# Performance work log

Hardware: AMD Instinct MI355X
Metric: run time of the kernel (lower is better)

## Reference

```python
"""Hybrid decoder trunk: parallel gated token mixers (causal multi-scale pooling + RG-LRU recurrence), then a squared-ReLU MLP.

Inputs:
  x            (BATCH, SEQ, D_MODEL) float32 residual-stream input
  meta_tokens  (N_META, D_MODEL) learned meta tokens prepended to every sequence
  per-layer parameters stacked along a leading DEPTH axis, plus a final RMSNorm gain.
Output:
  (BATCH, SEQ, D_MODEL): final-normed hidden states of the real tokens (meta tokens dropped).
"""
import jax, jax.numpy as jnp
from jax import lax

D_MODEL = 2048
BATCH = 2
SEQ = 4096
DEPTH = 1

N_META = 16
POOL_WIDTH = D_MODEL
POOL_WINDOWS = (2, 4, 8, 16)
POOL_GROUPS = len(POOL_WINDOWS)
POOL_GROUP_DIM = POOL_WIDTH // POOL_GROUPS
LRU_WIDTH = D_MODEL
LRU_HEAD_DIM = 256
LRU_HEADS = LRU_WIDTH // LRU_HEAD_DIM
CONV_WIDTH = 4
LRU_C = 8.0
D_FF = 4 * D_MODEL
NORM_EPS = 1e-6
IN_SPLITS = (POOL_WIDTH,
             POOL_WIDTH + LRU_WIDTH,
             POOL_WIDTH + 2 * LRU_WIDTH,
             POOL_WIDTH + 2 * LRU_WIDTH + D_MODEL)
IN_COLS = POOL_WIDTH + 2 * LRU_WIDTH + 2 * D_MODEL


def rmsnorm(x, g):
    xf = x.astype(jnp.float32)
    y = xf * lax.rsqrt(jnp.mean(xf * xf, axis=-1, keepdims=True) + NORM_EPS)
    return (y * g.astype(jnp.float32)).astype(x.dtype)


def causal_window_mean(v, w):
    """Mean over positions max(0, t-w+1)..t via cumulative sums. v: (B,T,C) float32."""
    T = v.shape[1]
    c = lax.cumsum(v, axis=1)
    c_shift = jnp.pad(c, ((0, 0), (w, 0), (0, 0)))[:, :T]
    cnt = jnp.minimum(jnp.arange(1, T + 1), w).astype(jnp.float32)
    return (c - c_shift) / cnt[None, :, None]


def pool_mixer(v, pool_w, pool_scale):
    """Multi-scale causal pooling: per group (window mean - token), per-group linear map, per-channel scale."""
    B, T, _ = v.shape
    vf = v.astype(jnp.float32)
    diffs = []
    for g, w in enumerate(POOL_WINDOWS):
        vg = vf[..., g * POOL_GROUP_DIM:(g + 1) * POOL_GROUP_DIM]
        diffs.append(causal_window_mean(vg, w) - vg)
    d = jnp.stack(diffs, axis=2)
    y = jnp.einsum('btgc,gcd->btgd', d, pool_w.astype(jnp.float32))
    y = y.reshape(B, T, POOL_WIDTH) * pool_scale.astype(jnp.float32)
    return y.astype(v.dtype)


def causal_depthwise_conv(x, w, b):
    """x: (B,T,C), w: (CONV_WIDTH, C); y_t = sum_k w[k] x_{t-CONV_WIDTH+1+k} + b."""
    y = lax.conv_general_dilated(
        x, w[:, None, :].astype(x.dtype), window_strides=(1,),
        padding=((CONV_WIDTH - 1, 0),),
        dimension_numbers=('NWC', 'WIO', 'NWC'),
        feature_group_count=x.shape[-1])
    return y + b.astype(x.dtype)


def rg_lru(xc, gate_a_w, gate_a_b, gate_x_w, gate_x_b, lam):
    """Real-gated linear recurrent unit over positions. xc: (B,T,LRU_WIDTH)."""
    B, T, W = xc.shape
    xf = xc.astype(jnp.float32)
    xh = xf.reshape(B, T, LRU_HEADS, LRU_HEAD_DIM)
    r = jax.nn.sigmoid(jnp.einsum('bthi,hij->bthj', xh, gate_a_w.astype(jnp.float32))
                       + gate_a_b.astype(jnp.float32)).reshape(B, T, W)
    i = jax.nn.sigmoid(jnp.einsum('bthi,hij->bthj', xh, gate_x_w.astype(jnp.float32))
                       + gate_x_b.astype(jnp.float32)).reshape(B, T, W)
    log_a = -LRU_C * r * jax.nn.softplus(-lam.astype(jnp.float32))
    a = jnp.exp(log_a)
    mult = jnp.sqrt(-jnp.expm1(2.0 * log_a))
    bt = mult * (i * xf)

    def combine(left, right):
        a1, b1 = left
        a2, b2 = right
        return a1 * a2, a2 * b1 + b2

    _, h = lax.associative_scan(combine, (a, bt), axis=1)
    return h.astype(xc.dtype)


def setup_inputs(seed: int = 0) -> dict:
    key = jax.random.key(seed)
    ks = jax.random.split(key, 20)
    f32 = jnp.float32
    x = jax.random.normal(ks[0], (BATCH, SEQ, D_MODEL), f32)
    meta_tokens = jax.random.normal(ks[1], (N_META, D_MODEL), f32)
    norm1_g = 1.0 + 0.02 * jax.random.normal(ks[2], (DEPTH, D_MODEL), f32)
    w_in = jax.random.normal(ks[3], (DEPTH, D_MODEL, IN_COLS), f32) * D_MODEL ** -0.5
    pool_w = jax.random.normal(ks[4], (DEPTH, POOL_GROUPS, POOL_GROUP_DIM, POOL_GROUP_DIM), f32) * POOL_GROUP_DIM ** -0.5
    pool_scale = 1.0 + 0.02 * jax.random.normal(ks[5], (DEPTH, POOL_WIDTH), f32)
    conv_w = jax.random.normal(ks[6], (DEPTH, CONV_WIDTH, LRU_WIDTH), f32) * CONV_WIDTH ** -0.5
    conv_b = 0.01 * jax.random.normal(ks[7], (DEPTH, LRU_WIDTH), f32)
    gate_a_w = jax.random.normal(ks[8], (DEPTH, LRU_HEADS, LRU_HEAD_DIM, LRU_HEAD_DIM), f32) * LRU_HEAD_DIM ** -0.5
    gate_a_b = 0.01 * jax.random.normal(ks[9], (DEPTH, LRU_HEADS, LRU_HEAD_DIM), f32)
    gate_x_w = jax.random.normal(ks[10], (DEPTH, LRU_HEADS, LRU_HEAD_DIM, LRU_HEAD_DIM), f32) * LRU_HEAD_DIM ** -0.5
    gate_x_b = 0.01 * jax.random.normal(ks[11], (DEPTH, LRU_HEADS, LRU_HEAD_DIM), f32)
    u = jax.random.uniform(ks[12], (DEPTH, LRU_WIDTH), f32, minval=0.9, maxval=0.999)
    s = u ** (1.0 / LRU_C)
    lru_lambda = jnp.log(s) - jnp.log1p(-s)
    w_out = jax.random.normal(ks[13], (DEPTH, D_MODEL, D_MODEL), f32) * D_MODEL ** -0.5
    norm2_g = 1.0 + 0.02 * jax.random.normal(ks[14], (DEPTH, D_MODEL), f32)
    mlp_w1 = jax.random.normal(ks[15], (DEPTH, D_MODEL, D_FF), f32) * D_MODEL ** -0.5
    mlp_w2 = jax.random.normal(ks[16], (DEPTH, D_FF, D_MODEL), f32) * D_FF ** -0.5
    final_g = 1.0 + 0.02 * jax.random.normal(ks[17], (D_MODEL,), f32)
    return {"x": x, "meta_tokens": meta_tokens, "norm1_g": norm1_g, "w_in": w_in,
            "pool_w": pool_w, "pool_scale": pool_scale, "conv_w": conv_w, "conv_b": conv_b,
            "gate_a_w": gate_a_w, "gate_a_b": gate_a_b, "gate_x_w": gate_x_w, "gate_x_b": gate_x_b,
            "lru_lambda": lru_lambda, "w_out": w_out, "norm2_g": norm2_g,
            "mlp_w1": mlp_w1, "mlp_w2": mlp_w2, "final_g": final_g}


def reference(x, meta_tokens, norm1_g, w_in, pool_w, pool_scale, conv_w, conv_b,
              gate_a_w, gate_a_b, gate_x_w, gate_x_b, lru_lambda, w_out, norm2_g,
              mlp_w1, mlp_w2, final_g):
    B = x.shape[0]
    meta = jnp.broadcast_to(meta_tokens[None].astype(x.dtype), (B, N_META, x.shape[-1]))
    h = jnp.concatenate([meta, x], axis=1)
    for l in range(DEPTH):
        u = rmsnorm(h, norm1_g[l])
        proj = u @ w_in[l]
        v_pool, v_lru, v_gelu, g_pool, g_lru = jnp.split(proj, IN_SPLITS, axis=-1)
        pool_out = pool_mixer(v_pool, pool_w[l], pool_scale[l])
        xc = causal_depthwise_conv(v_lru, conv_w[l], conv_b[l])
        lru_out = rg_lru(xc, gate_a_w[l], gate_a_b[l], gate_x_w[l], gate_x_b[l],
                         lru_lambda[l]) * jax.nn.gelu(v_gelu)
        merged = jax.nn.sigmoid(g_pool) * pool_out + jax.nn.sigmoid(g_lru) * lru_out
        h = h + merged @ w_out[l]
        u2 = rmsnorm(h, norm2_g[l])
        h = h + jnp.square(jax.nn.relu(u2 @ mlp_w1[l])) @ mlp_w2[l]
    out = rmsnorm(h, final_g)
    return out[:, N_META:]
```

## Files before the change

kernel.hip:

```cpp
#include <hip/hip_runtime.h>
#include <cstdio>
#include <cstdint>

#ifndef MK_N_LAUNCHES
#define MK_N_LAUNCHES 1
#endif
#ifndef MK_SIMPLE_GEMM
#define MK_SIMPLE_GEMM 0
#endif

namespace pg8 {
#define PG8_LAS __attribute__((address_space(3)))
typedef unsigned short bf16_t;
typedef short bf16x8 __attribute__((ext_vector_type(8)));
typedef float f32x4 __attribute__((ext_vector_type(4)));
typedef unsigned u32x4 __attribute__((ext_vector_type(4)));
typedef unsigned u32x2 __attribute__((ext_vector_type(2)));
constexpr int BM = 256, BK = 64, HALF = 128, HTB = HALF * BK * 2  , STAGE_BYTES = 8 * HTB, NXCD = 8, WGM = 8;

__host__ __device__ __forceinline__ int lds_byte(int r, int c) { const int st = (r >> 4) * 2 + (c >> 5), rr = r & 15, cc = c & 31, ob = rr * 64 + cc * 2; return st * 1024 + (ob ^ (((ob >> 9) & 1) << 5)); }
__host__ __device__ __forceinline__ void stage_rc(int b, int& R, int& C) { const int st = b / 1024, sb = b % 1024, swz = sb ^ (((sb >> 9) & 1) << 5); R = (st >> 1) * 16 + swz / 64; C = (st & 1) * 32 + (swz % 64) / 2; }
__host__ __device__ __forceinline__ int perm32(int rho) { const int n = rho >> 4, i = rho & 15; return 8 * (i >> 2) + 4 * n + (i & 3); }

__device__ __forceinline__ int tid_opaque() { int t = (int)threadIdx.x; asm volatile("" : "+v"(t)); return t; }
struct Unit { int pm, pn; };
struct Gemm { const bf16_t* A; const bf16_t* Bt; int lda, K, tpg; };

struct StaticOrder {
    int nM, nN, nwg, G, c;
    __host__ __device__ void init(int M, int N, int G_, int c_) { nM = M / BM; nN = N / BM; nwg = nM * nN; G = G_; c = c_; }
    __host__ __device__ bool next(int i, Unit& u) const {
        const long L = (long)i * G + c; if (L >= nwg) return false;
        int wgid = (int)L; { const int q = nwg / NXCD, r = nwg % NXCD, xcd = wgid % NXCD, off = wgid / NXCD; wgid = (xcd < r ? xcd * (q + 1) : r * (q + 1) + (xcd - r) * q) + off; }
        const int nig = WGM * nN, gid = wgid / nig, fm = gid * WGM, gsz = (nM - fm) < WGM ? (nM - fm) : WGM;
        u.pm = fm + ((wgid % nig) % gsz); u.pn = (wgid % nig) / gsz; return true;
    }
    __device__ __forceinline__ void a_ready(const Unit&) const {}
    __device__ __forceinline__ void done(const Unit&) const {}
};

__device__ __forceinline__ unsigned cvt_pk_bf16(float lo, float hi) { unsigned r; asm volatile("v_cvt_pk_bf16_f32 %0, %1, %2" : "=v"(r) : "v"(lo), "v"(hi)); return r; }

template <class Epi, class Sched, bool ALIGN_EPI = false, bool SP2 = false>
__device__ __forceinline__ void gemm_phase(PG8_LAS unsigned char* lds, const Gemm g, const Sched& S, const Epi& E) {
    const int tid = tid_opaque(), wid = __builtin_amdgcn_readfirstlane(tid >> 6), lane = tid & 63, wr = wid >> 2, wc = wid & 3, fr = lane & 15, fq = lane >> 4;
    const int K = g.K, nt = K / BK, lda = g.lda;
    unsigned voffA[2], voffB[2];
#pragma unroll
    for (int i = 0; i < 2; ++i) { int R, C; stage_rc(tid * 16 + i * 8192, R, C); const int Rb = Epi::PERM ? ((R & ~31) + perm32(R & 31)) : R;
        voffA[i] = (unsigned)(R * lda + C) * 2u; voffB[i] = (unsigned)(Rb * K + C) * 2u; }
    const size_t kstep = (size_t)(BK * 2);
    const size_t hstepA = (size_t)HALF * lda * 2, hstepB = (size_t)HALF * K * 2;
    const size_t tstepA = 2 * hstepA, tstepB = 2 * hstepB;
    const unsigned ldsw = (unsigned)wid * 1024u;
    const int aoff = lds_byte(wr * 64 + fr, fq * 8), boff = lds_byte(wc * 32 + fr, fq * 8);
#define PG8_SA(b, h) (((b) * 2 + (h)) * HTB)
#define PG8_SB(b, h) ((4 + (b) * 2 + (h)) * HTB)
#define PG8_STAGE(bufoff, gbase, voff) do { _Pragma("unroll") for (int _i = 0; _i < 2; ++_i) \
        __builtin_amdgcn_global_load_lds((const unsigned*)((const char*)(gbase) + (voff)[_i]), (PG8_LAS unsigned*)(lds + (bufoff) + ldsw + _i * 8192), 16, 0, 0); } while (0)
#define PG8_LDA(dst, b, h) do { _Pragma("unroll") for (int m = 0; m < 4; ++m) _Pragma("unroll") for (int k = 0; k < 2; ++k) dst[m][k] = *(const PG8_LAS bf16x8*)(lds + PG8_SA(b, h) + aoff + m * 2048 + k * 1024); } while (0)
#define PG8_LDB(dst, b, h) do { _Pragma("unroll") for (int n = 0; n < 2; ++n) _Pragma("unroll") for (int k = 0; k < 2; ++k) dst[n][k] = *(const PG8_LAS bf16x8*)(lds + PG8_SB(b, h) + boff + n * 2048 + k * 1024); } while (0)
#define PG8_MMA(ai, bj, At, Bt) do { __builtin_amdgcn_s_setprio(1); _Pragma("unroll") for (int m = 0; m < 4; ++m) _Pragma("unroll") for (int n = 0; n < 2; ++n) _Pragma("unroll") for (int k = 0; k < 2; ++k) \
        acc[ai][bj][m][n] = __builtin_amdgcn_mfma_f32_16x16x32_bf16(Bt[n][k], At[m][k], acc[ai][bj][m][n], 0, 0, 0); __builtin_amdgcn_s_setprio(0); } while (0)
#define PG8_WAIT_V(n) asm volatile("s_waitcnt vmcnt(" #n ")" ::: "memory")
#define PG8_WAIT_L(n) asm volatile("s_waitcnt lgkmcnt(" #n ")" ::: "memory")
#define PG8_BAR __builtin_amdgcn_s_barrier()
#define PG8_SCHED __builtin_amdgcn_sched_barrier(0)
    Unit cur, nxt; int ui = 0;
    if (!S.next(0, cur)) return;
    f32x4 acc[2][2][4][2];
#pragma unroll
    for (int a = 0; a < 2; ++a)
#pragma unroll
        for (int b = 0; b < 2; ++b)
#pragma unroll
            for (int m = 0; m < 4; ++m)
#pragma unroll
                for (int n = 0; n < 2; ++n) acc[a][b][m][n] = (f32x4){0.f, 0.f, 0.f, 0.f};
    bf16x8 At[4][2], B0[2][2], B1[2][2];
    const char* cA = (const char*)g.A + (size_t)cur.pm * tstepA + (size_t)(cur.pn / g.tpg) * K * 2; const char* cB = (const char*)g.Bt + (size_t)cur.pn * tstepB;
    S.a_ready(cur);
    if constexpr (SP2) {
        PG8_STAGE(PG8_SB(0, 0), cB, voffB); PG8_STAGE(PG8_SB(0, 1), cB + hstepB, voffB); PG8_STAGE(PG8_SA(0, 0), cA, voffA); PG8_STAGE(PG8_SA(0, 1), cA + hstepA, voffA);
        if (wr == 1) PG8_BAR;
        PG8_WAIT_V(2); PG8_BAR;
        PG8_STAGE(PG8_SB(1, 0), cB + kstep, voffB); PG8_STAGE(PG8_SA(1, 0), cA + kstep, voffA); PG8_STAGE(PG8_SB(1, 1), cB + hstepB + kstep, voffB);
        PG8_WAIT_V(6); PG8_BAR;
    } else {
        PG8_STAGE(PG8_SB(0, 0), cB, voffB); PG8_STAGE(PG8_SA(0, 0), cA, voffA); PG8_STAGE(PG8_SB(0, 1), cB + hstepB, voffB); PG8_STAGE(PG8_SA(0, 1), cA + hstepA, voffA);
        if (wr == 1) PG8_BAR;
        PG8_WAIT_V(4); PG8_BAR;
        PG8_STAGE(PG8_SB(1, 0), cB + kstep, voffB); PG8_STAGE(PG8_SA(1, 0), cA + kstep, voffA); PG8_STAGE(PG8_SB(1, 1), cB + hstepB + kstep, voffB);
        PG8_WAIT_V(6); PG8_BAR;
    }
    for (;;) {
        const bool has_next = S.next(ui + 1, nxt);
        const char* nA = has_next ? (const char*)g.A + (size_t)nxt.pm * tstepA + (size_t)(nxt.pn / g.tpg) * K * 2 : cA; const char* nB = has_next ? (const char*)g.Bt + (size_t)nxt.pn * tstepB : cB;
        for (int t = 0; t < nt; t += 2) {
            const bool last = (t == nt - 2);
            const char* a1 = cA + (size_t)(t + 1) * kstep;
            const char* a2 = last ? nA : cA + (size_t)(t + 2) * kstep; const char* b2 = last ? nB : cB + (size_t)(t + 2) * kstep;
            const char* a3 = a2 + kstep; const char* b3 = b2 + kstep;
            if (last && has_next) S.a_ready(nxt);
            if constexpr (SP2) {
            PG8_LDB(B0, 0, 0); PG8_LDB(B1, 0, 1); PG8_SCHED; PG8_LDA(At, 0, 0); PG8_STAGE(PG8_SA(1, 1), a1 + hstepA, voffA);
            PG8_WAIT_V(8); PG8_WAIT_L(0); PG8_BAR; PG8_MMA(0, 0, At, B0); PG8_MMA(0, 1, At, B1); PG8_BAR; PG8_SCHED;
            PG8_LDA(At, 0, 1); PG8_STAGE(PG8_SB(0, 0), b2, voffB); PG8_STAGE(PG8_SB(0, 1), b2 + hstepB, voffB); PG8_STAGE(PG8_SA(0, 0), a2, voffA);
            PG8_WAIT_V(8); PG8_WAIT_L(0); PG8_BAR; PG8_MMA(1, 0, At, B0); PG8_MMA(1, 1, At, B1); PG8_BAR; PG8_SCHED;
            PG8_LDB(B0, 1, 0); PG8_LDB(B1, 1, 1); PG8_SCHED; PG8_LDA(At, 1, 0); PG8_STAGE(PG8_SA(0, 1), a2 + hstepA, voffA);
            PG8_WAIT_V(8); PG8_WAIT_L(0); PG8_BAR; PG8_MMA(0, 0, At, B0); PG8_MMA(0, 1, At, B1); PG8_BAR; PG8_SCHED;
            PG8_LDA(At, 1, 1); PG8_STAGE(PG8_SB(1, 0), b3, voffB); PG8_STAGE(PG8_SB(1, 1), b3 + hstepB, voffB); PG8_STAGE(PG8_SA(1, 0), a3, voffA);
            PG8_WAIT_V(8); PG8_WAIT_L(0); PG8_BAR; PG8_MMA(1, 0, At, B0); PG8_MMA(1, 1, At, B1); PG8_BAR; PG8_SCHED;
            } else {
            PG8_LDB(B0, 0, 0); PG8_SCHED; PG8_LDA(At, 0, 0); PG8_STAGE(PG8_SA(1, 1), a1 + hstepA, voffA);
            PG8_WAIT_L(8); PG8_BAR; PG8_WAIT_L(0); PG8_MMA(0, 0, At, B0); PG8_BAR; PG8_SCHED;
            PG8_LDB(B1, 0, 1); PG8_STAGE(PG8_SB(0, 0), b2, voffB);
            PG8_BAR; PG8_WAIT_L(0); PG8_MMA(0, 1, At, B1); PG8_BAR;
            PG8_LDA(At, 0, 1); PG8_STAGE(PG8_SA(0, 0), a2, voffA);
            PG8_BAR; PG8_WAIT_L(0); PG8_MMA(1, 0, At, B0); PG8_BAR; PG8_SCHED;
            PG8_STAGE(PG8_SB(0, 1), b2 + hstepB, voffB);
            PG8_WAIT_V(6); PG8_BAR; PG8_MMA(1, 1, At, B1); PG8_BAR;
            PG8_LDB(B0, 1, 0); PG8_SCHED; PG8_LDA(At, 1, 0); PG8_STAGE(PG8_SA(0, 1), a2 + hstepA, voffA);
            PG8_WAIT_L(8); PG8_BAR; PG8_WAIT_L(0); PG8_MMA(0, 0, At, B0); PG8_BAR; PG8_SCHED;
            PG8_LDB(B1, 1, 1); PG8_STAGE(PG8_SB(1, 0), b3, voffB);
            PG8_BAR; PG8_WAIT_L(0); PG8_MMA(0, 1, At, B1); PG8_BAR;
            PG8_LDA(At, 1, 1); PG8_STAGE(PG8_SA(1, 0), a3, voffA);
            PG8_BAR; PG8_WAIT_L(0); PG8_MMA(1, 0, At, B0); PG8_BAR; PG8_SCHED;
            PG8_STAGE(PG8_SB(1, 1), b3 + hstepB, voffB);
            PG8_WAIT_V(6); PG8_BAR; PG8_MMA(1, 1, At, B1); PG8_BAR;
            }
        }
        if constexpr (ALIGN_EPI) { if (wr == 0) PG8_BAR; }
        E(acc, cur, wr, wc, fr, fq); S.done(cur);
        if (!has_next) break;
#pragma unroll
        for (int a = 0; a < 2; ++a)
#pragma unroll
            for (int b = 0; b < 2; ++b)
#pragma unroll
                for (int m = 0; m < 4; ++m)
#pragma unroll
                    for (int n = 0; n < 2; ++n) acc[a][b][m][n] = (f32x4){0.f, 0.f, 0.f, 0.f};
        cur = nxt; cA = nA; cB = nB; ++ui;
        if constexpr (ALIGN_EPI) { if (wr == 1) PG8_BAR; }
    }
    PG8_WAIT_V(0);
    if constexpr (!ALIGN_EPI) { if (wr == 0) PG8_BAR; }
    PG8_BAR;
#undef PG8_SA
#undef PG8_SB
#undef PG8_STAGE
#undef PG8_LDA
#undef PG8_LDB
#undef PG8_MMA
#undef PG8_WAIT_V
#undef PG8_WAIT_L
#undef PG8_BAR
#undef PG8_SCHED
}

template <class Epi, class Sched>
__device__ __forceinline__ void gemm_simple(const Gemm g, const Sched& S, const Epi& E) {
    const int tid = tid_opaque(), wid = __builtin_amdgcn_readfirstlane(tid >> 6), lane = tid & 63, wr = wid >> 2, wc = wid & 3, fr = lane & 15, fq = lane >> 4;
    Unit cur;
    for (int ui = 0; S.next(ui, cur); ++ui) {
        f32x4 acc[2][2][4][2];
#pragma unroll
        for (int a = 0; a < 2; ++a)
#pragma unroll
            for (int b = 0; b < 2; ++b)
#pragma unroll
                for (int m = 0; m < 4; ++m)
#pragma unroll
                    for (int n = 0; n < 2; ++n) acc[a][b][m][n] = (f32x4){0.f, 0.f, 0.f, 0.f};
        const bf16_t* Ab = g.A + (size_t)cur.pm * 256 * g.lda + (size_t)(cur.pn / g.tpg) * g.K;
        const bf16_t* Bb = g.Bt + (size_t)cur.pn * 256 * g.K;
        for (int k0 = 0; k0 < g.K; k0 += 32) {
            bf16x8 a[2][4], b[2][2];
#pragma unroll
            for (int ai = 0; ai < 2; ++ai)
#pragma unroll
                for (int m = 0; m < 4; ++m) a[ai][m] = *(const bf16x8*)(Ab + (size_t)(128 * ai + 64 * wr + 16 * m + fr) * g.lda + k0 + 8 * fq);
#pragma unroll
            for (int bj = 0; bj < 2; ++bj)
#pragma unroll
                for (int n = 0; n < 2; ++n) { const int slot = 16 * n + fr; const int rr = Epi::PERM ? perm32(slot) : slot;
                    b[bj][n] = *(const bf16x8*)(Bb + (size_t)(128 * bj + 32 * wc + rr) * g.K + k0 + 8 * fq); }
#pragma unroll
            for (int ai = 0; ai < 2; ++ai)
#pragma unroll
                for (int bj = 0; bj < 2; ++bj)
#pragma unroll
                    for (int m = 0; m < 4; ++m)
#pragma unroll
                        for (int n = 0; n < 2; ++n) acc[ai][bj][m][n] = __builtin_amdgcn_mfma_f32_16x16x32_bf16(b[bj][n], a[ai][m], acc[ai][bj][m][n], 0, 0, 0);
        }
        E(acc, cur, wr, wc, fr, fq);
    }
    __syncthreads();
}
}

constexpr int NWAVES = 8;
constexpr int N_LAUNCHES = MK_N_LAUNCHES;
constexpr int NPHASES = 10;
constexpr int D = 2048, SEQ = 4096, BATCH = 2, NMETA = 16, MR = BATCH * SEQ, INC = 5 * D, DFF = 4 * D;
constexpr int NCHUNK = MR / 64;
constexpr float NORM_EPS = 1e-6f;
constexpr int PST = 4 * D;
constexpr int COL_VPOOL = 0, COL_VLRU = D, COL_G = 2 * D, COL_SGP = 3 * D;

constexpr size_t MiB = 1u << 20;
constexpr size_t WS_CTL = 0, CTL_ZERO_BYTES = 1 * MiB;
constexpr size_t WS_ROWSS1 = 256 * 1024, WS_ROWSS2 = 320 * 1024;
constexpr size_t WS_WIN_T = 1 * MiB;
constexpr size_t WS_XCB = WS_WIN_T, WS_H1BF = WS_WIN_T;
constexpr size_t WS_WOUT_T = 41 * MiB;
constexpr size_t WS_W1_T = 49 * MiB;
constexpr size_t WS_W2_T = 81 * MiB;
constexpr size_t WS_POOL_T = 113 * MiB;
constexpr size_t WS_GATE_T = 115 * MiB;
constexpr size_t WS_PROJ = 117 * MiB;
constexpr size_t WS_ACT = WS_PROJ;
constexpr size_t WS_U = 277 * MiB;
constexpr size_t WS_SMALL = 309 * MiB;
constexpr size_t WS_UMETA = WS_SMALL;
constexpr size_t WS_PROJMETA = WS_SMALL + 64 * 1024;
constexpr size_t WS_XCMETA = WS_SMALL + 320 * 1024;
constexpr size_t WS_HMETA = WS_SMALL + 448 * 1024;
constexpr size_t WS_NLS = WS_SMALL + 456 * 1024;
constexpr size_t WS_ACH = WS_SMALL + 1 * MiB;
constexpr size_t WS_BCH = WS_SMALL + 2 * MiB;
constexpr size_t WS_CARRY = WS_SMALL + 3 * MiB;
constexpr size_t WS_END = 313 * MiB;
constexpr int CW_TMO = 0, CW_BAR = 4096;

constexpr int RING_OFF = 0, RING_BYTES = 131072;
constexpr int LDSCTL_OFF = RING_BYTES, MISC_OFF = LDSCTL_OFF + 320;
constexpr int LDS_BYTES = 147456;

#define GAS __attribute__((address_space(1)))
#define LAS __attribute__((address_space(3)))
typedef unsigned short bf16;
typedef unsigned v4u __attribute__((ext_vector_type(4)));
typedef unsigned v2u __attribute__((ext_vector_type(2)));
typedef float f32x4 __attribute__((ext_vector_type(4)));
typedef short bf16x8 __attribute__((ext_vector_type(8)));
typedef GAS unsigned gu32;
#define RLX_AGENT __ATOMIC_RELAXED, __HIP_MEMORY_SCOPE_AGENT
#define LDS_WAIT() asm volatile("s_waitcnt lgkmcnt(0)" ::: "memory")
#define VM_WAIT() asm volatile("s_waitcnt vmcnt(0)" ::: "memory")
__device__ __forceinline__ unsigned f2bf(float f) { unsigned u = __builtin_bit_cast(unsigned, f); return (u + 0x7fffu + ((u >> 16) & 1u)) >> 16; }
__device__ __forceinline__ unsigned pk2(float lo, float hi) { return f2bf(lo) | (f2bf(hi) << 16); }
__device__ __forceinline__ float bflo(unsigned w) { return __builtin_bit_cast(float, w << 16); }
__device__ __forceinline__ float bfhi(unsigned w) { return __builtin_bit_cast(float, w & 0xffff0000u); }
__device__ __forceinline__ void unpack8(v4u w, float (&f)[8]) { f[0] = bflo(w.x); f[1] = bfhi(w.x); f[2] = bflo(w.y); f[3] = bfhi(w.y); f[4] = bflo(w.z); f[5] = bfhi(w.z); f[6] = bflo(w.w); f[7] = bfhi(w.w); }
__device__ __forceinline__ v4u pack8(const float (&f)[8]) { v4u w; w.x = pg8::cvt_pk_bf16(f[0], f[1]); w.y = pg8::cvt_pk_bf16(f[2], f[3]); w.z = pg8::cvt_pk_bf16(f[4], f[5]); w.w = pg8::cvt_pk_bf16(f[6], f[7]); return w; }
__device__ __forceinline__ float sigm(float z) { return __builtin_amdgcn_rcpf(1.f + __builtin_amdgcn_exp2f(-1.4426950408889634f * z)); }
__device__ __forceinline__ float expm1_neg(float x) {
    float p = 1.f / 5040.f; p = p * x + 1.f / 720.f; p = p * x + 1.f / 120.f; p = p * x + 1.f / 24.f; p = p * x + 1.f / 6.f; p = p * x + 0.5f; p = p * x + 1.f; p = p * x;
    const float q = __builtin_amdgcn_exp2f(1.4426950408889634f * x) - 1.f;
    return x > -0.25f ? p : q;
}
__device__ __forceinline__ float gelu_tanh(float x) { return x * sigm(1.5957691216057308f * (x + 0.044715f * x * x * x)); }
template <int S> __device__ __forceinline__ float dpp_shr(float oldv, float src) {
    return __builtin_bit_cast(float, __builtin_amdgcn_update_dpp(__builtin_bit_cast(int, oldv), __builtin_bit_cast(int, src), 0x110 + S, 0xf, 0xf, false));
}

typedef f32x4 AccT[2][2][4][2];
struct EpiProj {
    static constexpr bool PERM = true;
    bf16* O;
    __device__ __forceinline__ void operator()(AccT& acc, const pg8::Unit& u, int wr, int wc, int fr, int fq) const {
        const int row0 = u.pm * 256 + wr * 64 + fr;
        if (u.pn >= 16 && u.pn < 32) {
            const int col0 = COL_G + (u.pn - 16) * 128 + wc * 32 + 8 * fq;
#pragma unroll
            for (int ai = 0; ai < 2; ++ai)
#pragma unroll
                for (int m = 0; m < 4; ++m) { float o[8];
#pragma unroll
                    for (int e = 0; e < 8; ++e) o[e] = sigm(acc[ai][1][m][e >> 2][e & 3]) * gelu_tanh(acc[ai][0][m][e >> 2][e & 3]);
                    *(v4u*)(O + (size_t)(row0 + ai * 128 + m * 16) * PST + col0) = pack8(o); }
        } else {
            const bool sg = u.pn >= 32; const int col0 = (sg ? COL_SGP + (u.pn - 32) * 256 : u.pn * 256) + wc * 32 + 8 * fq;
#pragma unroll
            for (int ai = 0; ai < 2; ++ai)
#pragma unroll
                for (int m = 0; m < 4; ++m) { bf16* rowp = O + (size_t)(row0 + ai * 128 + m * 16) * PST + col0;
#pragma unroll
                    for (int bj = 0; bj < 2; ++bj) { float o[8];
#pragma unroll
                        for (int e = 0; e < 8; ++e) { const float v = acc[ai][bj][m][e >> 2][e & 3]; o[e] = sg ? sigm(v) : v; }
                        *(v4u*)(rowp + bj * 128) = pack8(o); } }
        }
    }
};
struct EpiPool {
    static constexpr bool PERM = true;
    bf16* proj; const float* pscale;
    __device__ __forceinline__ void operator()(AccT& acc, const pg8::Unit& u, int wr, int wc, int fr, int fq) const {
        const int row0 = u.pm * 256 + wr * 64 + fr, ch0 = u.pn * 256 + wc * 32 + 8 * fq;
        float ps[2][8];
#pragma unroll
        for (int bj = 0; bj < 2; ++bj) { const f32x4 a = *(const f32x4*)(pscale + ch0 + 128 * bj), b = *(const f32x4*)(pscale + ch0 + 128 * bj + 4);
#pragma unroll
            for (int e = 0; e < 4; ++e) { ps[bj][e] = a[e]; ps[bj][4 + e] = b[e]; } }
#pragma unroll
        for (int ai = 0; ai < 2; ++ai)
#pragma unroll
            for (int m = 0; m < 4; ++m) { bf16* rowp = proj + (size_t)(row0 + ai * 128 + m * 16) * PST + COL_SGP + ch0;
#pragma unroll
                for (int bj = 0; bj < 2; ++bj) { float gp[8], o[8]; unpack8(*(const v4u*)(rowp + 128 * bj), gp);
#pragma unroll
                    for (int e = 0; e < 8; ++e) o[e] = gp[e] * acc[ai][bj][m][e >> 2][e & 3] * ps[bj][e];
                    *(v4u*)(rowp + 128 * bj) = pack8(o); } }
    }
};
struct EpiGate {
    static constexpr bool PERM = true;
    bf16* proj; const bf16* xcb; const float* ba; const float* bx; const float* nls; float* ach; float* bch;
    __device__ __forceinline__ void operator()(AccT& acc, const pg8::Unit& u, int wr, int wc, int fr, int fq) const {
        const int row0 = u.pm * 256 + wr * 64 + fr, ch0 = u.pn * 128 + wc * 32 + 8 * fq;
        float cba[8], cbx[8], cnl[8];
        { const f32x4 a0 = *(const f32x4*)(ba + ch0), a1 = *(const f32x4*)(ba + ch0 + 4), b0 = *(const f32x4*)(bx + ch0), b1 = *(const f32x4*)(bx + ch0 + 4), c0 = *(const f32x4*)(nls + ch0), c1 = *(const f32x4*)(nls + ch0 + 4);
#pragma unroll
          for (int e = 0; e < 4; ++e) { cba[e] = a0[e]; cba[4 + e] = a1[e]; cbx[e] = b0[e]; cbx[4 + e] = b1[e]; cnl[e] = c0[e]; cnl[4 + e] = c1[e]; } }
        const int lane15 = (pg8::tid_opaque() & 63) | 15;
#pragma unroll
        for (int ai = 0; ai < 2; ++ai)
#pragma unroll
            for (int m = 0; m < 4; ++m) { float xc[8]; unpack8(*(const v4u*)(xcb + (size_t)(row0 + ai * 128 + m * 16) * D + ch0), xc);
#pragma unroll
                for (int e = 0; e < 8; ++e) { const float r = sigm(acc[ai][0][m][e >> 2][e & 3] + cba[e]), ig = sigm(acc[ai][1][m][e >> 2][e & 3] + cbx[e]);
                    const float t = expm1_neg(cnl[e] * r);
                    acc[ai][0][m][e >> 2][e & 3] = 1.f + t; acc[ai][1][m][e >> 2][e & 3] = __builtin_amdgcn_sqrtf(-t * (2.f + t)) * ig * xc[e]; }
                asm volatile("" ::: "memory"); __builtin_amdgcn_sched_barrier(0); }
#pragma unroll
        for (int ai = 0; ai < 2; ++ai) {
#pragma unroll
            for (int m = 0; m < 4; ++m)
#pragma unroll
                for (int e = 0; e < 8; ++e) { float A = acc[ai][0][m][e >> 2][e & 3], B = acc[ai][1][m][e >> 2][e & 3], As, Bs;
                    As = dpp_shr<1>(1.f, A); Bs = dpp_shr<1>(0.f, B); B = A * Bs + B; A = A * As;
                    As = dpp_shr<2>(1.f, A); Bs = dpp_shr<2>(0.f, B); B = A * Bs + B; A = A * As;
                    As = dpp_shr<4>(1.f, A); Bs = dpp_shr<4>(0.f, B); B = A * Bs + B; A = A * As;
                    As = dpp_shr<8>(1.f, A); Bs = dpp_shr<8>(0.f, B); B = A * Bs + B; A = A * As;
                    acc[ai][0][m][e >> 2][e & 3] = A; acc[ai][1][m][e >> 2][e & 3] = B; if (e == 7) __builtin_amdgcn_sched_barrier(0); }
#pragma unroll
            for (int m = 1; m < 4; ++m)
#pragma unroll
                for (int e = 0; e < 8; ++e) { const float CA = __shfl(acc[ai][0][m - 1][e >> 2][e & 3], lane15), CB = __shfl(acc[ai][1][m - 1][e >> 2][e & 3], lane15);
                    const float A = acc[ai][0][m][e >> 2][e & 3], B = acc[ai][1][m][e >> 2][e & 3];
                    acc[ai][1][m][e >> 2][e & 3] = A * CB + B; acc[ai][0][m][e >> 2][e & 3] = A * CA; }
#pragma unroll
            for (int m = 0; m < 4; ++m) { bf16* rowp = proj + (size_t)(row0 + ai * 128 + m * 16) * PST + ch0; float gg[8], oh[8], oa[8];
                unpack8(*(const v4u*)(rowp + COL_G), gg);
#pragma unroll
                for (int e = 0; e < 8; ++e) { oh[e] = gg[e] * acc[ai][1][m][e >> 2][e & 3]; oa[e] = gg[e] * acc[ai][0][m][e >> 2][e & 3]; }
                *(v4u*)(rowp + COL_VLRU) = pack8(oh); *(v4u*)(rowp + COL_G) = pack8(oa);
                asm volatile("" ::: "memory"); __builtin_amdgcn_sched_barrier(0); }
            if (fr == 15) { const int chunk = u.pm * 4 + 2 * ai + wr; float* pa = ach + (size_t)chunk * D + ch0; float* pb = bch + (size_t)chunk * D + ch0;
                *(f32x4*)pa = acc[ai][0][3][0]; *(f32x4*)(pa + 4) = acc[ai][0][3][1]; *(f32x4*)pb = acc[ai][1][3][0]; *(f32x4*)(pb + 4) = acc[ai][1][3][1]; }
        }
    }
};
struct EpiH1 {
    static constexpr bool PERM = false;
    const float* x; float* out; bf16* h1bf; float* rowss;
    __device__ __forceinline__ void operator()(AccT& acc, const pg8::Unit& u, int wr, int wc, int fr, int fq) const {
        const int row0 = u.pm * 256 + wr * 64 + fr, col0 = u.pn * 256 + wc * 32 + 4 * fq;
#pragma unroll
        for (int ai = 0; ai < 2; ++ai)
#pragma unroll
            for (int m = 0; m < 4; ++m) { const int row = row0 + ai * 128 + m * 16; const size_t off = (size_t)row * D + col0; float ss = 0.f;
#pragma unroll
                for (int bj = 0; bj < 2; ++bj)
#pragma unroll
                    for (int n = 0; n < 2; ++n) { const f32x4 h = *(const f32x4*)(x + off + bj * 128 + n * 16) + acc[ai][bj][m][n];
                        *(f32x4*)(out + off + bj * 128 + n * 16) = h; ss += (h[0] * h[0] + h[1] * h[1]) + (h[2] * h[2] + h[3] * h[3]);
                        v2u w; w.x = pg8::cvt_pk_bf16(h[0], h[1]); w.y = pg8::cvt_pk_bf16(h[2], h[3]); *(v2u*)(h1bf + off + bj * 128 + n * 16) = w; }
                ss += __shfl_xor(ss, 16); ss += __shfl_xor(ss, 32);
                if (fq == 0) atomicAdd(rowss + row, ss); }
    }
};
struct EpiAct {
    static constexpr bool PERM = true;
    bf16* O; const float* rowss;
    __device__ __forceinline__ void operator()(AccT& acc, const pg8::Unit& u, int wr, int wc, int fr, int fq) const {
        const int row0 = u.pm * 256 + wr * 64 + fr, col0 = u.pn * 256 + wc * 32 + 8 * fq;
#pragma unroll
        for (int ai = 0; ai < 2; ++ai)
#pragma unroll
            for (int m = 0; m < 4; ++m) { const int row = row0 + ai * 128 + m * 16; const float rs = rsqrtf(rowss[row] * (1.f / D) + NORM_EPS); bf16* rowp = O + (size_t)row * DFF + col0;
#pragma unroll
                for (int bj = 0; bj < 2; ++bj) { float o[8];
#pragma unroll
                    for (int e = 0; e < 8; ++e) { const float v = fmaxf(rs * acc[ai][bj][m][e >> 2][e & 3], 0.f); o[e] = v * v; }
                    *(v4u*)(rowp + bj * 128) = pack8(o); } }
    }
};
struct EpiOut {
    static constexpr bool PERM = false;
    float* out; float* rowss;
    __device__ __forceinline__ void operator()(AccT& acc, const pg8::Unit& u, int wr, int wc, int fr, int fq) const {
        const int row0 = u.pm * 256 + wr * 64 + fr, col0 = u.pn * 256 + wc * 32 + 4 * fq;
#pragma unroll
        for (int ai = 0; ai < 2; ++ai)
#pragma unroll
            for (int m = 0; m < 4; ++m) { const int row = row0 + ai * 128 + m * 16; const size_t off = (size_t)row * D + col0; float ss = 0.f;
#pragma unroll
                for (int bj = 0; bj < 2; ++bj)
#pragma unroll
                    for (int n = 0; n < 2; ++n) { const f32x4 h = *(const f32x4*)(out + off + bj * 128 + n * 16) + acc[ai][bj][m][n];
                        *(f32x4*)(out + off + bj * 128 + n * 16) = h; ss += (h[0] * h[0] + h[1] * h[1]) + (h[2] * h[2] + h[3] * h[3]); }
                ss += __shfl_xor(ss, 16); ss += __shfl_xor(ss, 32);
                if (fq == 0) atomicAdd(rowss + row, ss); }
    }
};

#define XB_TMO      128
#define XB_XCNT(j)  (256  + 64 * (j))
#define XB_XSUB(j)  (1280 + 64 * (j))
#define XB_XGEN(j)  (2304 + 64 * (j))
#define XB_TOP      3328
#define XB_TOPGEN   3392
#define XCD_BAR_WORDS 3456
#define XB_SPIN_CAP (1u << 18)
__device__ __forceinline__ unsigned xb_ld(unsigned* p)              { return __hip_atomic_load(p, __ATOMIC_RELAXED, __HIP_MEMORY_SCOPE_AGENT); }
__device__ __forceinline__ unsigned xb_add(unsigned* p, unsigned v) { return __hip_atomic_fetch_add(p, v, __ATOMIC_RELAXED, __HIP_MEMORY_SCOPE_AGENT); }
__device__ __forceinline__ unsigned xb_xcc_id() { return (unsigned)__builtin_amdgcn_s_getreg((3 << 11) | 20) & 0xFu; }
#define XB_SPIN(cond, bar) do { unsigned _sp = 0; while (cond) { __builtin_amdgcn_s_sleep(1); \
    if ((++_sp & 255u) == 0u) { if (xb_ld(&(bar)[XB_TMO])) break; if (_sp > XB_SPIN_CAP) { atomicAdd(&(bar)[XB_TMO], 1u); break; } } } } while (0)
struct XcdBarrier { unsigned* bar; unsigned x; volatile LAS unsigned* st; };
__device__ __forceinline__ XcdBarrier xcd_barrier_post(unsigned* bar, volatile LAS unsigned* st) {
    XcdBarrier b; b.bar = bar; b.x = xb_xcc_id(); b.st = st;
    if (threadIdx.x == 0) (void)xb_add(&bar[XB_XCNT(b.x)], 1u);
    return b;
}
__device__ __forceinline__ void xcd_barrier_complete(unsigned* bar, unsigned x, unsigned& nloc, unsigned& nx) {
    const unsigned G = gridDim.x * gridDim.y * gridDim.z;
    unsigned sum, cnt, mine, sp = 0u;
    for (;;) {
        sum = 0u; cnt = 0u; mine = 0u;
#pragma unroll
        for (unsigned j = 0; j < 16; ++j) { const unsigned c = xb_ld(&bar[XB_XCNT(j)]); sum += c; cnt += (c > 0u) ? 1u : 0u; mine = (j == x) ? c : mine; }
        if (sum == G) break;
        __builtin_amdgcn_s_sleep(1);
        if ((++sp & 255u) == 0u) { if (xb_ld(&bar[XB_TMO])) break; if (sp > XB_SPIN_CAP) { atomicAdd(&bar[XB_TMO], 1u); break; } }
    }
    nloc = mine > 0u ? mine : 1u; nx = cnt > 0u ? cnt : 1u;
}
__device__ __forceinline__ void xcd_barrier(const XcdBarrier& b) {
    asm volatile("s_waitcnt vmcnt(0)" ::: "memory");
    __syncthreads();
    if (threadIdx.x == 0) {
        unsigned* bar = b.bar;
        __builtin_amdgcn_s_waitcnt(0);
        unsigned nloc = b.st[0], nx = b.st[1];
        if (nloc == 0u) { xcd_barrier_complete(bar, b.x, nloc, nx); b.st[0] = nloc; b.st[1] = nx; }
        const unsigned old = xb_add(&bar[XB_XSUB(b.x)], 1u);
        const unsigned gen = old / nloc;
        if (old + 1u == (gen + 1u) * nloc) {
            __builtin_amdgcn_fence(__ATOMIC_RELEASE, "agent");
            asm volatile("s_waitcnt vmcnt(0)" ::: "memory");
            const unsigned og = xb_add(&bar[XB_TOP], 1u);
            const unsigned tg = og / nx;
            if (og + 1u == (tg + 1u) * nx) xb_add(&bar[XB_TOPGEN], 1u);
            else XB_SPIN(xb_ld(&bar[XB_TOPGEN]) == tg, bar);
            __builtin_amdgcn_fence(__ATOMIC_ACQUIRE, "agent");
            xb_add(&bar[XB_XGEN(b.x)], 1u);
            asm volatile("s_waitcnt vmcnt(0)" ::: "memory");
        } else {
            XB_SPIN(xb_ld(&bar[XB_XGEN(b.x)]) == gen, bar);
            __builtin_amdgcn_fence(__ATOMIC_ACQUIRE, "agent");
            asm volatile("s_waitcnt vmcnt(0)" ::: "memory");
        }
    }
    __syncthreads();
}

__device__ __forceinline__ float wave_sum(float v) {
#pragma unroll
    for (int o = 1; o < 64; o <<= 1) v += __shfl_xor(v, o);
    return v;
}
__device__ __forceinline__ void p0_tr_item(const float* W, int ldw, int k0, int n0, bf16* WT, int ldt, int dst_row0, const float* scale, LAS float* scr, int lane) {
#pragma unroll 8
    for (int i = 0; i < 32; ++i) { const int kk = 2 * i + (lane >> 5); float v = W[(size_t)(k0 + kk) * ldw + n0 + (lane & 31)]; if (scale) v *= scale[k0 + kk]; scr[kk * 33 + (lane & 31)] = v; }
    LDS_WAIT(); asm volatile("" ::: "memory");
    const int c = lane & 7;
#pragma unroll
    for (int j = 0; j < 4; ++j) { const int n = (lane >> 3) + 8 * j; const LAS float* s = scr + (8 * c) * 33 + n;
        v4u o; o.x = pk2(s[0 * 33], s[1 * 33]); o.y = pk2(s[2 * 33], s[3 * 33]); o.z = pk2(s[4 * 33], s[5 * 33]); o.w = pk2(s[6 * 33], s[7 * 33]);
        *(v4u*)(WT + (size_t)(dst_row0 + n) * ldt + k0 + 8 * c) = o; }
    LDS_WAIT(); asm volatile("" ::: "memory");
}
__device__ __forceinline__ void rms_row_to_bf16(const float* xrow, const float* g, bf16* orow, int lane) {
    const f32x4* xr = (const f32x4*)xrow + lane; const f32x4* gr = (const f32x4*)g + lane;
    f32x4 v[8]; float s = 0.f;
#pragma unroll
    for (int j = 0; j < 8; ++j) { v[j] = xr[64 * j]; s += (v[j][0] * v[j][0] + v[j][1] * v[j][1]) + (v[j][2] * v[j][2] + v[j][3] * v[j][3]); }
    const float rs = rsqrtf(wave_sum(s) * (1.f / D) + NORM_EPS);
    v2u* o8 = (v2u*)orow + lane;
#pragma unroll
    for (int j = 0; j < 8; ++j) { const f32x4 gg = gr[64 * j]; v2u w; w.x = pk2(v[j][0] * rs * gg[0], v[j][1] * rs * gg[1]); w.y = pk2(v[j][2] * rs * gg[2], v[j][3] * rs * gg[3]); o8[64 * j] = w; }
}
__device__ __forceinline__ void load_row8(const bf16* proj, const float* pmeta, int b, int tpos, int cg, int c0, float (&f)[8]) {
    if (tpos >= 0) unpack8(*(const v4u*)(proj + (size_t)(b * SEQ + tpos) * PST + cg * D + c0), f);
    else { const float* p = pmeta + (size_t)(NMETA + tpos) * (2 * D) + cg * D + c0; const f32x4 a = *(const f32x4*)p, c = *(const f32x4*)(p + 4);
#pragma unroll
        for (int e = 0; e < 4; ++e) { f[e] = a[e]; f[4 + e] = c[e]; } }
}

struct Args { const float* in[18]; float* out; unsigned char* ws; int ph_lo, ph_hi, li, pad; };
__global__ void __launch_bounds__(NWAVES * 64, 2) fwd_kernel(Args args) {
    extern __shared__ __attribute__((aligned(16))) unsigned char lds_raw[];
    LAS unsigned char* lds = (LAS unsigned char*)lds_raw;
    volatile LAS unsigned* MISC = (volatile LAS unsigned*)(lds + MISC_OFF);
#define tid (pg8::tid_opaque())
#define lane (pg8::tid_opaque() & 63)
#define wave (__builtin_amdgcn_readfirstlane(pg8::tid_opaque() >> 6))
    const int G = gridDim.x; const int bx = blockIdx.x; const int vcu = (G % 8 == 0) ? (bx % 8) * (G / 8) + bx / 8 : bx;
    unsigned char* ws = args.ws;
    gu32* ctl = (gu32*)(ws + WS_CTL);
    const float* x = args.in[0]; const float* meta = args.in[1]; const float* norm1_g = args.in[2]; const float* w_in = args.in[3];
    const float* pool_w = args.in[4]; const float* pool_scale = args.in[5]; const float* conv_w = args.in[6]; const float* conv_b = args.in[7];
    const float* gate_a_w = args.in[8]; const float* gate_a_b = args.in[9]; const float* gate_x_w = args.in[10]; const float* gate_x_b = args.in[11];
    const float* lru_lambda = args.in[12]; const float* w_out = args.in[13]; const float* norm2_g = args.in[14]; const float* mlp_w1 = args.in[15];
    const float* mlp_w2 = args.in[16]; const float* final_g = args.in[17];
    float* out = args.out;
    bf16* WIN_T = (bf16*)(ws + WS_WIN_T); bf16* WOUT_T = (bf16*)(ws + WS_WOUT_T); bf16* W1_T = (bf16*)(ws + WS_W1_T); bf16* W2_T = (bf16*)(ws + WS_W2_T);
    bf16* POOL_T = (bf16*)(ws + WS_POOL_T); bf16* GATE_T = (bf16*)(ws + WS_GATE_T);
    bf16* PROJ = (bf16*)(ws + WS_PROJ); bf16* ACT = (bf16*)(ws + WS_ACT); bf16* U = (bf16*)(ws + WS_U); bf16* DBUF = U; bf16* MERGED = U;
    bf16* XCB = (bf16*)(ws + WS_XCB); bf16* H1BF = (bf16*)(ws + WS_H1BF); bf16* UMETA = (bf16*)(ws + WS_UMETA);
    float* PROJMETA = (float*)(ws + WS_PROJMETA); float* XCMETA = (float*)(ws + WS_XCMETA); float* HMETA = (float*)(ws + WS_HMETA); float* NLS = (float*)(ws + WS_NLS);
    float* ACH = (float*)(ws + WS_ACH); float* BCH = (float*)(ws + WS_BCH); float* CARRY = (float*)(ws + WS_CARRY);
    float* ROWSS1 = (float*)(ws + WS_ROWSS1); float* ROWSS2 = (float*)(ws + WS_ROWSS2);

    for (int u = tid; u < (LDS_BYTES - LDSCTL_OFF) / 4; u += NWAVES * 64) ((LAS unsigned*)(lds + LDSCTL_OFF))[u] = 0u;
    __syncthreads();
    XcdBarrier bar; bar.bar = (unsigned*)(ctl + CW_BAR); bar.x = 0; bar.st = nullptr;
    if (N_LAUNCHES == 1) bar = xcd_barrier_post((unsigned*)(ctl + CW_BAR), MISC + 8);
#define GRID_BAR() do { if (N_LAUNCHES == 1) xcd_barrier(bar); } while (0)
    const int lo = args.ph_lo, hi = args.ph_hi;
#ifndef MK_PHASE_MASK
#define MK_PHASE_MASK 0x3ff
#endif
#define IN(k) (((MK_PHASE_MASK >> (k)) & 1) && lo <= (k) && (k) < hi)
#define BOTH(k) (IN(k) && IN((k) + 1))
#if MK_SIMPLE_GEMM
#define RUN_GEMM(EpiT, g, S, E) pg8::gemm_simple<EpiT, pg8::StaticOrder>(g, S, E)
#else
#define RUN_GEMM(EpiT, g, S, E) pg8::gemm_phase<EpiT, pg8::StaticOrder, true, true>(lds + RING_OFF, g, S, E)
#endif

    if (IN(0)) {
        LAS float* scr = (LAS float*)(lds + RING_OFF + wave * 16384);
        const int gw = vcu * NWAVES + wave, NGW = G * NWAVES;
        constexpr int I_IN = 32 * 320, I_OUT = 32 * 64, I_1 = 32 * 256, I_2 = 128 * 64, I_P = 4 * 8 * 16, I_G = 2 * 8 * 4 * 8;
        constexpr int NITEMS = I_IN + I_OUT + I_1 + I_2 + I_P + I_G;
        for (int it = gw; it < NITEMS; it += NGW) {
            int r = it;
            if (r < I_IN) { const int kb = r / 320, nb = r % 320, n0 = 32 * nb; int dr = n0;
                if (n0 >= 4 * D) { const int ch = n0 - 4 * D; dr = 256 * (16 + (ch >> 7)) + 128 + (ch & 127); }
                else if (n0 >= 3 * D) dr = 4 * D + (n0 - 3 * D);
                else if (n0 >= 2 * D) { const int ch = n0 - 2 * D; dr = 256 * (16 + (ch >> 7)) + (ch & 127); }
                p0_tr_item(w_in, INC, 64 * kb, n0, WIN_T, D, dr, nullptr, scr, lane); continue; } r -= I_IN;
            if (r < I_OUT) { const int kb = r / 64, nb = r % 64; p0_tr_item(w_out, D, 64 * kb, 32 * nb, WOUT_T, D, 32 * nb, nullptr, scr, lane); continue; } r -= I_OUT;
            if (r < I_1) { const int kb = r / 256, nb = r % 256; p0_tr_item(mlp_w1, DFF, 64 * kb, 32 * nb, W1_T, D, 32 * nb, norm2_g, scr, lane); continue; } r -= I_1;
            if (r < I_2) { const int kb = r / 64, nb = r % 64; p0_tr_item(mlp_w2, D, 64 * kb, 32 * nb, W2_T, DFF, 32 * nb, nullptr, scr, lane); continue; } r -= I_2;
            if (r < I_P) { const int g = r / 128, q = r % 128, kb = q / 16, nb = q % 16; p0_tr_item(pool_w + (size_t)g * 512 * 512, 512, 64 * kb, 32 * nb, POOL_T, 512, 512 * g + 32 * nb, nullptr, scr, lane); continue; } r -= I_P;
            { const int gate = r / 256, q = r % 256, h = q / 32, q2 = q % 32, kb = q2 / 8, nb = q2 % 8, j0 = 32 * nb;
              p0_tr_item((gate ? gate_x_w : gate_a_w) + (size_t)h * 65536, 256, 64 * kb, j0, GATE_T, 256, 256 * (2 * h + (j0 >> 7)) + 128 * gate + (j0 & 127), nullptr, scr, lane); }
        }
        for (int m = gw; m < MR + NMETA; m += NGW) {
            if (m < MR) rms_row_to_bf16(x + (size_t)m * D, norm1_g, U + (size_t)m * D, lane);
            else rms_row_to_bf16(meta + (size_t)(m - MR) * D, norm1_g, UMETA + (size_t)(m - MR) * D, lane);
        }
        if (bx == 0) for (int c = tid; c < D; c += NWAVES * 64) NLS[c] = -8.f * log1pf(expf(-lru_lambda[c]));
        if (BOTH(0)) GRID_BAR();
    }

    if (IN(1)) {
        { pg8::Gemm g{U, WIN_T, D, D, 1 << 30}; pg8::StaticOrder S; S.init(MR, INC, G, bx); EpiProj E{PROJ};
          RUN_GEMM(EpiProj, g, S, E); }
        __syncthreads();
        for (int nb = bx; nb < 256; nb += G) {
            const int fr = lane & 15, fq = lane >> 4, n0 = 16 * nb;
            f32x4 acc = (f32x4){0.f, 0.f, 0.f, 0.f};
#pragma unroll
            for (int kk = 0; kk < 8; ++kk) { const int k = 256 * wave + 32 * kk + 8 * fq;
                const bf16x8 a = *(const bf16x8*)(UMETA + (size_t)fr * D + k), b = *(const bf16x8*)(WIN_T + (size_t)(n0 + fr) * D + k);
                acc = __builtin_amdgcn_mfma_f32_16x16x32_bf16(a, b, acc, 0, 0, 0); }
            LAS f32x4* red = (LAS f32x4*)(lds + RING_OFF);
            red[wave * 64 + lane] = acc;
            __syncthreads();
            if (wave == 0) { f32x4 s = red[lane];
#pragma unroll
                for (int w = 1; w < 8; ++w) s += red[w * 64 + lane];
#pragma unroll
                for (int r = 0; r < 4; ++r) PROJMETA[(size_t)(4 * fq + r) * (2 * D) + n0 + fr] = s[r]; }
            __syncthreads();
        }
        if (BOTH(1)) GRID_BAR();
    }

    if (IN(2)) {
        for (int it = bx; it < 513; it += G) {
            if (it < 512) {
                const int g = wave & 3, w = 2 << g, c0 = 512 * g + 8 * lane, tbase = it * 16 + (wave >> 2) * 8;
                float cw[4][8], cb[8];
#pragma unroll
                for (int k = 0; k < 4; ++k) { const f32x4 a = *(const f32x4*)(conv_w + k * D + c0), b = *(const f32x4*)(conv_w + k * D + c0 + 4);
#pragma unroll
                    for (int e = 0; e < 4; ++e) { cw[k][e] = a[e]; cw[k][4 + e] = b[e]; } }
                { const f32x4 a = *(const f32x4*)(conv_b + c0), b = *(const f32x4*)(conv_b + c0 + 4);
#pragma unroll
                  for (int e = 0; e < 4; ++e) { cb[e] = a[e]; cb[4 + e] = b[e]; } }
                const float inv_w = 1.f / (float)w;
                for (int tt = 0; tt < 8; ++tt) {
                    const int m = tbase + tt, b = m >> 12, t = m & (SEQ - 1);
                    float s[8], cur[8], f[8];
                    load_row8(PROJ, PROJMETA, b, t, 0, c0, cur);
#pragma unroll
                    for (int e = 0; e < 8; ++e) s[e] = cur[e];
                    for (int j = 1; j < w; ++j) { load_row8(PROJ, PROJMETA, b, t - j, 0, c0, f);
#pragma unroll
                        for (int e = 0; e < 8; ++e) s[e] += f[e]; }
#pragma unroll
                    for (int e = 0; e < 8; ++e) s[e] = s[e] * inv_w - cur[e];
                    *(v4u*)(DBUF + (size_t)m * D + c0) = pack8(s);
#pragma unroll
                    for (int e = 0; e < 8; ++e) s[e] = cb[e];
#pragma unroll
                    for (int k = 0; k < 4; ++k) { load_row8(PROJ, PROJMETA, b, t - 3 + k, 1, c0, f);
#pragma unroll
                        for (int e = 0; e < 8; ++e) s[e] += cw[k][e] * f[e]; }
                    *(v4u*)(XCB + (size_t)m * D + c0) = pack8(s);
                }
            } else {
                for (int i = tid; i < NMETA * D; i += NWAVES * 64) { const int p = i >> 11, c = i & (D - 1); float s = conv_b[c];
                    for (int k = 0; k < 4; ++k) { const int q = p - 3 + k; if (q >= 0) s += conv_w[k * D + c] * PROJMETA[(size_t)q * (2 * D) + D + c]; }
                    XCMETA[i] = s; }
            }
        }
        if (BOTH(2)) GRID_BAR();
    }

    if (IN(3)) {
#ifndef MK_P3_MASK
#define MK_P3_MASK 7
#endif
        if (MK_P3_MASK & 1) { pg8::Gemm g{DBUF, POOL_T, D, 512, 2}; pg8::StaticOrder S; S.init(MR, D, G, bx); EpiPool E{PROJ, pool_scale};
          RUN_GEMM(EpiPool, g, S, E); }
        if (MK_P3_MASK & 2) { int kg = 256; asm volatile("" : "+s"(kg));
          pg8::Gemm g{XCB, GATE_T, D, kg, 2}; pg8::StaticOrder S; S.init(MR, 2 * D, G, bx); EpiGate E{PROJ, XCB, gate_a_b, gate_x_b, NLS, ACH, BCH};
          RUN_GEMM(EpiGate, g, S, E); }
        __syncthreads();
        if (MK_P3_MASK & 4) for (int h = bx; h < 8; h += G) {
            LAS float* xs = (LAS float*)(lds + RING_OFF);
            LAS float* rg = (LAS float*)(lds + RING_OFF + 16384);
            for (int i = tid; i < 16 * 256; i += NWAVES * 64) xs[i] = XCMETA[(size_t)(i >> 8) * D + 256 * h + (i & 255)];
            __syncthreads();
            const int j = tid & 255, gate = tid >> 8;
            const float* W = (gate ? gate_x_w : gate_a_w) + (size_t)h * 65536;
            const float bias = (gate ? gate_x_b : gate_a_b)[256 * h + j];
            float a16[16];
#pragma unroll
            for (int p = 0; p < 16; ++p) a16[p] = bias;
            for (int i = 0; i < 256; ++i) { const float wv = W[i * 256 + j];
#pragma unroll
                for (int p = 0; p < 16; ++p) a16[p] += xs[p * 256 + i] * wv; }
#pragma unroll
            for (int p = 0; p < 16; ++p) rg[(gate * 16 + p) * 256 + j] = sigm(a16[p]);
            __syncthreads();
            if (tid < 256) { const int ch = 256 * h + tid; const float nl = NLS[ch]; float hh = 0.f;
                for (int p = 0; p < 16; ++p) { const float r = rg[p * 256 + tid], ig = rg[(16 + p) * 256 + tid], la = nl * r, a = expf(la), mult = sqrtf(-expm1f(2.f * la));
                    hh = a * hh + mult * ig * xs[p * 256 + tid]; }
                HMETA[ch] = hh; }
            __syncthreads();
        }
        if (BOTH(3)) GRID_BAR();
    }

    if (IN(4)) {
        const int gid = bx * (NWAVES * 64) + tid;
        if (gid < BATCH * D) { const int b = gid >> 11, c = gid & (D - 1); float carry = HMETA[c];
#pragma unroll 8
            for (int k = 0; k < 64; ++k) { const size_t o = (size_t)(b * 64 + k) * D + c; CARRY[o] = carry; carry = ACH[o] * carry + BCH[o]; } }
        if (BOTH(4)) GRID_BAR();
    }

    if (IN(5)) {
        const int gw = vcu * NWAVES + wave, NGW = G * NWAVES;
        for (int m = gw; m < MR; m += NGW) { const bf16* rowp = PROJ + (size_t)m * PST; const float* cr = CARRY + (size_t)(m >> 6) * D;
#pragma unroll
            for (int q = 0; q < 4; ++q) { const int c = 512 * q + 8 * lane; float p1[8], gh[8], ga[8], o[8];
                unpack8(*(const v4u*)(rowp + COL_SGP + c), p1); unpack8(*(const v4u*)(rowp + COL_VLRU + c), gh); unpack8(*(const v4u*)(rowp + COL_G + c), ga);
                const f32x4 c0 = *(const f32x4*)(cr + c), c1 = *(const f32x4*)(cr + c + 4);
#pragma unroll
                for (int e = 0; e < 8; ++e) o[e] = p1[e] + gh[e] + ga[e] * (e < 4 ? c0[e & 3] : c1[e & 3]);
                *(v4u*)(MERGED + (size_t)m * D + c) = pack8(o); } }
        if (BOTH(5)) GRID_BAR();
    }

    if (IN(6)) {
        { pg8::Gemm g{MERGED, WOUT_T, D, D, 1 << 30}; pg8::StaticOrder S; S.init(MR, D, G, bx); EpiH1 E{x, out, H1BF, ROWSS1};
          RUN_GEMM(EpiH1, g, S, E); }
        if (BOTH(6)) GRID_BAR();
    }
    if (IN(7)) {
        { pg8::Gemm g{H1BF, W1_T, D, D, 1 << 30}; pg8::StaticOrder S; S.init(MR, DFF, G, bx); EpiAct E{ACT, ROWSS1};
          RUN_GEMM(EpiAct, g, S, E); }
        if (BOTH(7)) GRID_BAR();
    }
    if (IN(8)) {
        { pg8::Gemm g{ACT, W2_T, DFF, DFF, 1 << 30}; pg8::StaticOrder S; S.init(MR, D, G, bx); EpiOut E{out, ROWSS2};
          RUN_GEMM(EpiOut, g, S, E); }
        if (BOTH(8)) GRID_BAR();
    }
    if (IN(9)) {
        const int gw = vcu * NWAVES + wave, NGW = G * NWAVES;
        for (int m = gw; m < MR; m += NGW) { const float rs = rsqrtf(ROWSS2[m] * (1.f / D) + NORM_EPS); f32x4* orow = (f32x4*)(out + (size_t)m * D) + lane; const f32x4* gr = (const f32x4*)final_g + lane;
#pragma unroll
            for (int j = 0; j < 8; ++j) { f32x4 v = orow[64 * j]; const f32x4 gg = gr[64 * j]; v = v * rs * gg; orow[64 * j] = v; } }
    }
#undef IN
#undef BOTH
#undef tid
#undef lane
#undef wave
}

extern "C" void kernel_launch(void* const* d_in, const int* in_sizes, int n_in, void* d_out, int out_size, void* d_ws, size_t ws_size, hipStream_t stream) {
    static int grid = 0;
    if (grid == 0) {
        if (n_in != 18 || in_sizes[0] != MR * D || out_size != MR * D || ws_size < WS_END) { fprintf(stderr, "kernel_launch: unexpected shapes or workspace (n_in %d, ws %zu)\n", n_in, ws_size); grid = -1; return; }
        int dev = 0, cus = 0;
        if (hipGetDevice(&dev) != hipSuccess || hipDeviceGetAttribute(&cus, hipDeviceAttributeMultiprocessorCount, dev) != hipSuccess) { grid = -1; return; }
        if (hipFuncSetAttribute((const void*)fwd_kernel, hipFuncAttributeMaxDynamicSharedMemorySize, LDS_BYTES) != hipSuccess) { grid = -1; return; }
        (void)hipGetLastError();
        grid = cus;
    }
    if (grid < 0) return;
    (void)hipMemsetAsync((char*)d_ws + WS_CTL, 0, CTL_ZERO_BYTES, stream);
    Args a{};
    for (int i = 0; i < 18; ++i) a.in[i] = (const float*)d_in[i];
    a.out = (float*)d_out; a.ws = (unsigned char*)d_ws;
    if (N_LAUNCHES == 1) { a.ph_lo = 0; a.ph_hi = NPHASES; a.li = 0; hipLaunchKernelGGL(fwd_kernel, dim3(grid), dim3(NWAVES * 64), LDS_BYTES, stream, a); }
    else for (int li = 0; li < NPHASES; ++li) { a.ph_lo = li; a.ph_hi = li + 1; a.li = li; hipLaunchKernelGGL(fwd_kernel, dim3(grid), dim3(NWAVES * 64), LDS_BYTES, stream, a); }
}
```

Measured before the change: 1.257 ms.

## Fuse pooling/conv build with pool and gate GEMMs into per-chunk mixer phase

```diff
diff --git a/kernel.hip b/kernel.hip
--- a/kernel.hip
+++ b/kernel.hip
@@ -203,7 +203,7 @@
 
 constexpr int NWAVES = 8;
 constexpr int N_LAUNCHES = MK_N_LAUNCHES;
-constexpr int NPHASES = 10;
+constexpr int NPHASES = 9;
 constexpr int D = 2048, SEQ = 4096, BATCH = 2, NMETA = 16, MR = BATCH * SEQ, INC = 5 * D, DFF = 4 * D;
 constexpr int NCHUNK = MR / 64;
 constexpr float NORM_EPS = 1e-6f;
@@ -296,75 +296,6 @@
         }
     }
 };
-struct EpiPool {
-    static constexpr bool PERM = true;
-    bf16* proj; const float* pscale;
-    __device__ __forceinline__ void operator()(AccT& acc, const pg8::Unit& u, int wr, int wc, int fr, int fq) const {
-        const int row0 = u.pm * 256 + wr * 64 + fr, ch0 = u.pn * 256 + wc * 32 + 8 * fq;
-        float ps[2][8];
-#pragma unroll
-        for (int bj = 0; bj < 2; ++bj) { const f32x4 a = *(const f32x4*)(pscale + ch0 + 128 * bj), b = *(const f32x4*)(pscale + ch0 + 128 * bj + 4);
-#pragma unroll
-            for (int e = 0; e < 4; ++e) { ps[bj][e] = a[e]; ps[bj][4 + e] = b[e]; } }
-#pragma unroll
-        for (int ai = 0; ai < 2; ++ai)
-#pragma unroll
-            for (int m = 0; m < 4; ++m) { bf16* rowp = proj + (size_t)(row0 + ai * 128 + m * 16) * PST + COL_SGP + ch0;
-#pragma unroll
-                for (int bj = 0; bj < 2; ++bj) { float gp[8], o[8]; unpack8(*(const v4u*)(rowp + 128 * bj), gp);
-#pragma unroll
-                    for (int e = 0; e < 8; ++e) o[e] = gp[e] * acc[ai][bj][m][e >> 2][e & 3] * ps[bj][e];
-                    *(v4u*)(rowp + 128 * bj) = pack8(o); } }
-    }
-};
-struct EpiGate {
-    static constexpr bool PERM = true;
-    bf16* proj; const bf16* xcb; const float* ba; const float* bx; const float* nls; float* ach; float* bch;
-    __device__ __forceinline__ void operator()(AccT& acc, const pg8::Unit& u, int wr, int wc, int fr, int fq) const {
-        const int row0 = u.pm * 256 + wr * 64 + fr, ch0 = u.pn * 128 + wc * 32 + 8 * fq;
-        float cba[8], cbx[8], cnl[8];
-        { const f32x4 a0 = *(const f32x4*)(ba + ch0), a1 = *(const f32x4*)(ba + ch0 + 4), b0 = *(const f32x4*)(bx + ch0), b1 = *(const f32x4*)(bx + ch0 + 4), c0 = *(const f32x4*)(nls + ch0), c1 = *(const f32x4*)(nls + ch0 + 4);
-#pragma unroll
-          for (int e = 0; e < 4; ++e) { cba[e] = a0[e]; cba[4 + e] = a1[e]; cbx[e] = b0[e]; cbx[4 + e] = b1[e]; cnl[e] = c0[e]; cnl[4 + e] = c1[e]; } }
-        const int lane15 = (pg8::tid_opaque() & 63) | 15;
-#pragma unroll
-        for (int ai = 0; ai < 2; ++ai)
-#pragma unroll
-            for (int m = 0; m < 4; ++m) { float xc[8]; unpack8(*(const v4u*)(xcb + (size_t)(row0 + ai * 128 + m * 16) * D + ch0), xc);
-#pragma unroll
-                for (int e = 0; e < 8; ++e) { const float r = sigm(acc[ai][0][m][e >> 2][e & 3] + cba[e]), ig = sigm(acc[ai][1][m][e >> 2][e & 3] + cbx[e]);
-                    const float t = expm1_neg(cnl[e] * r);
-                    acc[ai][0][m][e >> 2][e & 3] = 1.f + t; acc[ai][1][m][e >> 2][e & 3] = __builtin_amdgcn_sqrtf(-t * (2.f + t)) * ig * xc[e]; }
-                asm volatile("" ::: "memory"); __builtin_amdgcn_sched_barrier(0); }
-#pragma unroll
-        for (int ai = 0; ai < 2; ++ai) {
-#pragma unroll
-            for (int m = 0; m < 4; ++m)
-#pragma unroll
-                for (int e = 0; e < 8; ++e) { float A = acc[ai][0][m][e >> 2][e & 3], B = acc[ai][1][m][e >> 2][e & 3], As, Bs;
-                    As = dpp_shr<1>(1.f, A); Bs = dpp_shr<1>(0.f, B); B = A * Bs + B; A = A * As;
-                    As = dpp_shr<2>(1.f, A); Bs = dpp_shr<2>(0.f, B); B = A * Bs + B; A = A * As;
-                    As = dpp_shr<4>(1.f, A); Bs = dpp_shr<4>(0.f, B); B = A * Bs + B; A = A * As;
-                    As = dpp_shr<8>(1.f, A); Bs = dpp_shr<8>(0.f, B); B = A * Bs + B; A = A * As;
-                    acc[ai][0][m][e >> 2][e & 3] = A; acc[ai][1][m][e >> 2][e & 3] = B; if (e == 7) __builtin_amdgcn_sched_barrier(0); }
-#pragma unroll
-            for (int m = 1; m < 4; ++m)
-#pragma unroll
-                for (int e = 0; e < 8; ++e) { const float CA = __shfl(acc[ai][0][m - 1][e >> 2][e & 3], lane15), CB = __shfl(acc[ai][1][m - 1][e >> 2][e & 3], lane15);
-                    const float A = acc[ai][0][m][e >> 2][e & 3], B = acc[ai][1][m][e >> 2][e & 3];
-                    acc[ai][1][m][e >> 2][e & 3] = A * CB + B; acc[ai][0][m][e >> 2][e & 3] = A * CA; }
-#pragma unroll
-            for (int m = 0; m < 4; ++m) { bf16* rowp = proj + (size_t)(row0 + ai * 128 + m * 16) * PST + ch0; float gg[8], oh[8], oa[8];
-                unpack8(*(const v4u*)(rowp + COL_G), gg);
-#pragma unroll
-                for (int e = 0; e < 8; ++e) { oh[e] = gg[e] * acc[ai][1][m][e >> 2][e & 3]; oa[e] = gg[e] * acc[ai][0][m][e >> 2][e & 3]; }
-                *(v4u*)(rowp + COL_VLRU) = pack8(oh); *(v4u*)(rowp + COL_G) = pack8(oa);
-                asm volatile("" ::: "memory"); __builtin_amdgcn_sched_barrier(0); }
-            if (fr == 15) { const int chunk = u.pm * 4 + 2 * ai + wr; float* pa = ach + (size_t)chunk * D + ch0; float* pb = bch + (size_t)chunk * D + ch0;
-                *(f32x4*)pa = acc[ai][0][3][0]; *(f32x4*)(pa + 4) = acc[ai][0][3][1]; *(f32x4*)pb = acc[ai][1][3][0]; *(f32x4*)(pb + 4) = acc[ai][1][3][1]; }
-        }
-    }
-};
 struct EpiH1 {
     static constexpr bool PERM = false;
     const float* x; float* out; bf16* h1bf; float* rowss;
@@ -513,6 +444,125 @@
         for (int e = 0; e < 4; ++e) { f[e] = a[e]; f[4 + e] = c[e]; } }
 }
 
+
+constexpr int MX_AD = 0, MX_AX = 65536;
+__device__ __forceinline__ v4u load_row8p(const bf16* proj, const float* pmeta, int b, int tpos, int cg, int c0) {
+    if (tpos >= 0) return *(const v4u*)(proj + (size_t)(b * SEQ + tpos) * PST + cg * D + c0);
+    const float* p = pmeta + (size_t)(NMETA + tpos) * (2 * D) + cg * D + c0; const f32x4 a = *(const f32x4*)p, c = *(const f32x4*)(p + 4);
+    v4u w; w.x = pg8::cvt_pk_bf16(a[0], a[1]); w.y = pg8::cvt_pk_bf16(a[2], a[3]); w.z = pg8::cvt_pk_bf16(c[0], c[1]); w.w = pg8::cvt_pk_bf16(c[2], c[3]); return w;
+}
+template <int W> __device__ __forceinline__ void build_d(const bf16* proj, const float* pmeta, LAS unsigned char* lds, int b, int tl0, int g, int t) {
+    const int kc = t & 63, rb = t >> 6, c0 = 512 * g + 8 * kc;
+    v4u v[W + 7];
+#pragma unroll
+    for (int i = 0; i < W + 7; ++i) v[i] = load_row8p(proj, pmeta, b, tl0 + 8 * rb - (W - 1) + i, 0, c0);
+    float s[8], f[8], o[8];
+#pragma unroll
+    for (int e = 0; e < 8; ++e) s[e] = 0.f;
+#pragma unroll
+    for (int i = 0; i < W; ++i) { unpack8(v[i], f);
+#pragma unroll
+        for (int e = 0; e < 8; ++e) s[e] += f[e]; }
+#pragma unroll
+    for (int r = 0; r < 8; ++r) { unpack8(v[r + W - 1], f);
+#pragma unroll
+        for (int e = 0; e < 8; ++e) o[e] = s[e] * (1.f / W) - f[e];
+        const int row = 8 * rb + r;
+        *(LAS v4u*)(lds + MX_AD + row * 1024 + ((kc ^ (row & 15)) << 4)) = pack8(o);
+        if (r < 7) { float fo[8]; unpack8(v[r + W], f); unpack8(v[r], fo);
+#pragma unroll
+            for (int e = 0; e < 8; ++e) s[e] += f[e] - fo[e]; } }
+}
+__device__ __forceinline__ void build_xc(const bf16* proj, const float* pmeta, const float* conv_w, const float* conv_b, LAS unsigned char* lds, int b, int tl0, int s, int t) {
+    const int kc = t & 31, rb = t >> 5, c0 = 256 * s + 8 * kc;
+    v4u v[7];
+#pragma unroll
+    for (int i = 0; i < 7; ++i) v[i] = load_row8p(proj, pmeta, b, tl0 + 4 * rb - 3 + i, 1, c0);
+    float o[4][8], f[8];
+    { const f32x4 a = *(const f32x4*)(conv_b + c0), c = *(const f32x4*)(conv_b + c0 + 4);
+#pragma unroll
+      for (int r = 0; r < 4; ++r)
+#pragma unroll
+          for (int e = 0; e < 4; ++e) { o[r][e] = a[e]; o[r][4 + e] = c[e]; } }
+#pragma unroll
+    for (int k = 0; k < 4; ++k) { const f32x4 a = *(const f32x4*)(conv_w + k * D + c0), c = *(const f32x4*)(conv_w + k * D + c0 + 4);
+#pragma unroll
+        for (int r = 0; r < 4; ++r) { unpack8(v[r + k], f);
+#pragma unroll
+            for (int e = 0; e < 4; ++e) { o[r][e] += a[e] * f[e]; o[r][4 + e] += c[e] * f[4 + e]; } } }
+#pragma unroll
+    for (int r = 0; r < 4; ++r) { const int row = 4 * rb + r; *(LAS v4u*)(lds + MX_AX + row * 512 + ((kc ^ (row & 15)) << 4)) = pack8(o[r]); }
+}
+__device__ __forceinline__ void mixer_wave(LAS unsigned char* lds, const bf16* POOL_T, const bf16* GATE_T, const bf16* PROJ, const float* pscale, const float* ba, const float* bx, const float* nls,
+                                           bf16* M0, bf16* M1, float* ach, float* bch, int chunk, int chs, int wv, int ln) {
+    const int fr = ln & 15, fq = ln >> 4;
+    const int brow = chs + 8 * (fr >> 2) + (fr & 3);
+    const bf16* pB = POOL_T + (size_t)brow * 512 + 8 * fq;
+    const bf16* gA = GATE_T + (size_t)brow * 256 + 8 * fq;
+    const bf16* gX = gA + (size_t)D * 256;
+    f32x4 accp[4][2], accr[4][2], acci[4][2];
+#pragma unroll
+    for (int m = 0; m < 4; ++m)
+#pragma unroll
+        for (int n = 0; n < 2; ++n) { accp[m][n] = (f32x4){0.f, 0.f, 0.f, 0.f}; accr[m][n] = (f32x4){0.f, 0.f, 0.f, 0.f}; acci[m][n] = (f32x4){0.f, 0.f, 0.f, 0.f}; }
+    const LAS unsigned char* ad = lds + MX_AD + fr * 1024;
+    const LAS unsigned char* ax = lds + MX_AX + fr * 512;
+#pragma unroll
+    for (int ks = 0; ks < 16; ++ks) {
+        const bf16x8 b0 = *(const bf16x8*)(pB + ks * 32), b1 = *(const bf16x8*)(pB + 4 * 512 + ks * 32);
+#pragma unroll
+        for (int m = 0; m < 4; ++m) { const bf16x8 a = *(const LAS bf16x8*)(ad + m * 16384 + (((4 * ks + fq) ^ fr) << 4));
+            accp[m][0] = __builtin_amdgcn_mfma_f32_16x16x32_bf16(b0, a, accp[m][0], 0, 0, 0); accp[m][1] = __builtin_amdgcn_mfma_f32_16x16x32_bf16(b1, a, accp[m][1], 0, 0, 0); }
+    }
+#pragma unroll
+    for (int ks = 0; ks < 8; ++ks) {
+        const bf16x8 r0 = *(const bf16x8*)(gA + ks * 32), r1 = *(const bf16x8*)(gA + 4 * 256 + ks * 32), i0 = *(const bf16x8*)(gX + ks * 32), i1 = *(const bf16x8*)(gX + 4 * 256 + ks * 32);
+#pragma unroll
+        for (int m = 0; m < 4; ++m) { const bf16x8 a = *(const LAS bf16x8*)(ax + m * 8192 + (((4 * ks + fq) ^ fr) << 4));
+            accr[m][0] = __builtin_amdgcn_mfma_f32_16x16x32_bf16(r0, a, accr[m][0], 0, 0, 0); accr[m][1] = __builtin_amdgcn_mfma_f32_16x16x32_bf16(r1, a, accr[m][1], 0, 0, 0);
+            acci[m][0] = __builtin_amdgcn_mfma_f32_16x16x32_bf16(i0, a, acci[m][0], 0, 0, 0); acci[m][1] = __builtin_amdgcn_mfma_f32_16x16x32_bf16(i1, a, acci[m][1], 0, 0, 0); }
+    }
+    const int ch0 = chs + 8 * fq;
+    float cba[8], cbx[8], cnl[8];
+    { const f32x4 a0 = *(const f32x4*)(ba + ch0), a1 = *(const f32x4*)(ba + ch0 + 4), b0 = *(const f32x4*)(bx + ch0), b1 = *(const f32x4*)(bx + ch0 + 4), c0 = *(const f32x4*)(nls + ch0), c1 = *(const f32x4*)(nls + ch0 + 4);
+#pragma unroll
+      for (int e = 0; e < 4; ++e) { cba[e] = a0[e]; cba[4 + e] = a1[e]; cbx[e] = b0[e]; cbx[4 + e] = b1[e]; cnl[e] = c0[e]; cnl[4 + e] = c1[e]; } }
+#pragma unroll
+    for (int m = 0; m < 4; ++m) { float xc[8]; unpack8(*(const LAS v4u*)(ax + m * 8192 + (((4 * wv + fq) ^ fr) << 4)), xc);
+#pragma unroll
+        for (int e = 0; e < 8; ++e) { const float r = sigm(accr[m][e >> 2][e & 3] + cba[e]), ig = sigm(acci[m][e >> 2][e & 3] + cbx[e]);
+            const float t = expm1_neg(cnl[e] * r);
+            accr[m][e >> 2][e & 3] = 1.f + t; acci[m][e >> 2][e & 3] = __builtin_amdgcn_sqrtf(-t * (2.f + t)) * ig * xc[e]; } }
+#pragma unroll
+    for (int m = 0; m < 4; ++m)
+#pragma unroll
+        for (int e = 0; e < 8; ++e) { float A = accr[m][e >> 2][e & 3], B = acci[m][e >> 2][e & 3], As, Bs;
+            As = dpp_shr<1>(1.f, A); Bs = dpp_shr<1>(0.f, B); B = A * Bs + B; A = A * As;
+            As = dpp_shr<2>(1.f, A); Bs = dpp_shr<2>(0.f, B); B = A * Bs + B; A = A * As;
+            As = dpp_shr<4>(1.f, A); Bs = dpp_shr<4>(0.f, B); B = A * Bs + B; A = A * As;
+            As = dpp_shr<8>(1.f, A); Bs = dpp_shr<8>(0.f, B); B = A * Bs + B; A = A * As;
+            accr[m][e >> 2][e & 3] = A; acci[m][e >> 2][e & 3] = B; }
+    const int lane15 = ln | 15;
+#pragma unroll
+    for (int m = 1; m < 4; ++m)
+#pragma unroll
+        for (int e = 0; e < 8; ++e) { const float CA = __shfl(accr[m - 1][e >> 2][e & 3], lane15), CB = __shfl(acci[m - 1][e >> 2][e & 3], lane15);
+            const float A = accr[m][e >> 2][e & 3], B = acci[m][e >> 2][e & 3];
+            acci[m][e >> 2][e & 3] = A * CB + B; accr[m][e >> 2][e & 3] = A * CA; }
+    float ps[8];
+    { const f32x4 a = *(const f32x4*)(pscale + ch0), c = *(const f32x4*)(pscale + ch0 + 4);
+#pragma unroll
+      for (int e = 0; e < 4; ++e) { ps[e] = a[e]; ps[4 + e] = c[e]; } }
+#pragma unroll
+    for (int m = 0; m < 4; ++m) { const size_t row = (size_t)chunk * 64 + 16 * m + fr; const bf16* rowp = PROJ + row * PST + ch0; float gg[8], sg[8], o0[8], o1[8];
+        unpack8(*(const v4u*)(rowp + COL_G), gg); unpack8(*(const v4u*)(rowp + COL_SGP), sg);
+#pragma unroll
+        for (int e = 0; e < 8; ++e) { o0[e] = sg[e] * ps[e] * accp[m][e >> 2][e & 3] + gg[e] * acci[m][e >> 2][e & 3]; o1[e] = gg[e] * accr[m][e >> 2][e & 3]; }
+        *(v4u*)(M0 + row * D + ch0) = pack8(o0); *(v4u*)(M1 + row * D + ch0) = pack8(o1); }
+    if (fr == 15) { float* pa = ach + (size_t)chunk * D + ch0; float* pb = bch + (size_t)chunk * D + ch0;
+        *(f32x4*)pa = accr[3][0]; *(f32x4*)(pa + 4) = accr[3][1]; *(f32x4*)pb = acci[3][0]; *(f32x4*)(pb + 4) = acci[3][1]; }
+}
+
 struct Args { const float* in[18]; float* out; unsigned char* ws; int ph_lo, ph_hi, li, pad; };
 __global__ void __launch_bounds__(NWAVES * 64, 2) fwd_kernel(Args args) {
     extern __shared__ __attribute__((aligned(16))) unsigned char lds_raw[];
@@ -532,9 +582,9 @@
     float* out = args.out;
     bf16* WIN_T = (bf16*)(ws + WS_WIN_T); bf16* WOUT_T = (bf16*)(ws + WS_WOUT_T); bf16* W1_T = (bf16*)(ws + WS_W1_T); bf16* W2_T = (bf16*)(ws + WS_W2_T);
     bf16* POOL_T = (bf16*)(ws + WS_POOL_T); bf16* GATE_T = (bf16*)(ws + WS_GATE_T);
-    bf16* PROJ = (bf16*)(ws + WS_PROJ); bf16* ACT = (bf16*)(ws + WS_ACT); bf16* U = (bf16*)(ws + WS_U); bf16* DBUF = U; bf16* MERGED = U;
-    bf16* XCB = (bf16*)(ws + WS_XCB); bf16* H1BF = (bf16*)(ws + WS_H1BF); bf16* UMETA = (bf16*)(ws + WS_UMETA);
-    float* PROJMETA = (float*)(ws + WS_PROJMETA); float* XCMETA = (float*)(ws + WS_XCMETA); float* HMETA = (float*)(ws + WS_HMETA); float* NLS = (float*)(ws + WS_NLS);
+    bf16* PROJ = (bf16*)(ws + WS_PROJ); bf16* ACT = (bf16*)(ws + WS_ACT); bf16* U = (bf16*)(ws + WS_U); bf16* MBUF0 = U;
+    bf16* MBUF1 = (bf16*)(ws + WS_XCB); bf16* H1BF = (bf16*)(ws + WS_H1BF); bf16* UMETA = (bf16*)(ws + WS_UMETA);
+    float* PROJMETA = (float*)(ws + WS_PROJMETA); float* HMETA = (float*)(ws + WS_HMETA); float* NLS = (float*)(ws + WS_NLS);
     float* ACH = (float*)(ws + WS_ACH); float* BCH = (float*)(ws + WS_BCH); float* CARRY = (float*)(ws + WS_CARRY);
     float* ROWSS1 = (float*)(ws + WS_ROWSS1); float* ROWSS2 = (float*)(ws + WS_ROWSS2);
 
@@ -545,8 +595,12 @@
 #define GRID_BAR() do { if (N_LAUNCHES == 1) xcd_barrier(bar); } while (0)
     const int lo = args.ph_lo, hi = args.ph_hi;
 #ifndef MK_PHASE_MASK
-#define MK_PHASE_MASK 0x3ff
+#define MK_PHASE_MASK 0x1ff
 #endif
+#ifndef MK_REP_MASK
+#define MK_REP_MASK 0
+#endif
+#define REP(k) for (int rep_ = 0; rep_ < 1 + ((MK_REP_MASK >> (k)) & 1); ++rep_)
 #define IN(k) (((MK_PHASE_MASK >> (k)) & 1) && lo <= (k) && (k) < hi)
 #define BOTH(k) (IN(k) && IN((k) + 1))
 #if MK_SIMPLE_GEMM
@@ -555,7 +609,7 @@
 #define RUN_GEMM(EpiT, g, S, E) pg8::gemm_phase<EpiT, pg8::StaticOrder, true, true>(lds + RING_OFF, g, S, E)
 #endif
 
-    if (IN(0)) {
+    if (IN(0)) { REP(0) {
         LAS float* scr = (LAS float*)(lds + RING_OFF + wave * 16384);
         const int gw = vcu * NWAVES + wave, NGW = G * NWAVES;
         constexpr int I_IN = 32 * 320, I_OUT = 32 * 64, I_1 = 32 * 256, I_2 = 128 * 64, I_P = 4 * 8 * 16, I_G = 2 * 8 * 4 * 8;
@@ -572,18 +626,19 @@
             if (r < I_2) { const int kb = r / 64, nb = r % 64; p0_tr_item(mlp_w2, D, 64 * kb, 32 * nb, W2_T, DFF, 32 * nb, nullptr, scr, lane); continue; } r -= I_2;
             if (r < I_P) { const int g = r / 128, q = r % 128, kb = q / 16, nb = q % 16; p0_tr_item(pool_w + (size_t)g * 512 * 512, 512, 64 * kb, 32 * nb, POOL_T, 512, 512 * g + 32 * nb, nullptr, scr, lane); continue; } r -= I_P;
             { const int gate = r / 256, q = r % 256, h = q / 32, q2 = q % 32, kb = q2 / 8, nb = q2 % 8, j0 = 32 * nb;
-              p0_tr_item((gate ? gate_x_w : gate_a_w) + (size_t)h * 65536, 256, 64 * kb, j0, GATE_T, 256, 256 * (2 * h + (j0 >> 7)) + 128 * gate + (j0 & 127), nullptr, scr, lane); }
+              p0_tr_item((gate ? gate_x_w : gate_a_w) + (size_t)h * 65536, 256, 64 * kb, j0, GATE_T, 256, D * gate + 256 * h + j0, nullptr, scr, lane); }
         }
         for (int m = gw; m < MR + NMETA; m += NGW) {
             if (m < MR) rms_row_to_bf16(x + (size_t)m * D, norm1_g, U + (size_t)m * D, lane);
             else rms_row_to_bf16(meta + (size_t)(m - MR) * D, norm1_g, UMETA + (size_t)(m - MR) * D, lane);
         }
         if (bx == 0) for (int c = tid; c < D; c += NWAVES * 64) NLS[c] = -8.f * log1pf(expf(-lru_lambda[c]));
+        }
         if (BOTH(0)) GRID_BAR();
     }
 
     if (IN(1)) {
-        { pg8::Gemm g{U, WIN_T, D, D, 1 << 30}; pg8::StaticOrder S; S.init(MR, INC, G, bx); EpiProj E{PROJ};
+        REP(1) { pg8::Gemm g{U, WIN_T, D, D, 1 << 30}; pg8::StaticOrder S; S.init(MR, INC, G, bx); EpiProj E{PROJ};
           RUN_GEMM(EpiProj, g, S, E); }
         __syncthreads();
         for (int nb = bx; nb < 256; nb += G) {
@@ -607,61 +662,22 @@
     }
 
     if (IN(2)) {
-        for (int it = bx; it < 513; it += G) {
-            if (it < 512) {
-                const int g = wave & 3, w = 2 << g, c0 = 512 * g + 8 * lane, tbase = it * 16 + (wave >> 2) * 8;
-                float cw[4][8], cb[8];
-#pragma unroll
-                for (int k = 0; k < 4; ++k) { const f32x4 a = *(const f32x4*)(conv_w + k * D + c0), b = *(const f32x4*)(conv_w + k * D + c0 + 4);
-#pragma unroll
-                    for (int e = 0; e < 4; ++e) { cw[k][e] = a[e]; cw[k][4 + e] = b[e]; } }
-                { const f32x4 a = *(const f32x4*)(conv_b + c0), b = *(const f32x4*)(conv_b + c0 + 4);
-#pragma unroll
-                  for (int e = 0; e < 4; ++e) { cb[e] = a[e]; cb[4 + e] = b[e]; } }
-                const float inv_w = 1.f / (float)w;
-                for (int tt = 0; tt < 8; ++tt) {
-                    const int m = tbase + tt, b = m >> 12, t = m & (SEQ - 1);
-                    float s[8], cur[8], f[8];
-                    load_row8(PROJ, PROJMETA, b, t, 0, c0, cur);
-#pragma unroll
-                    for (int e = 0; e < 8; ++e) s[e] = cur[e];
-                    for (int j = 1; j < w; ++j) { load_row8(PROJ, PROJMETA, b, t - j, 0, c0, f);
-#pragma unroll
-                        for (int e = 0; e < 8; ++e) s[e] += f[e]; }
-#pragma unroll
-                    for (int e = 0; e < 8; ++e) s[e] = s[e] * inv_w - cur[e];
-                    *(v4u*)(DBUF + (size_t)m * D + c0) = pack8(s);
-#pragma unroll
-                    for (int e = 0; e < 8; ++e) s[e] = cb[e];
-#pragma unroll
-                    for (int k = 0; k < 4; ++k) { load_row8(PROJ, PROJMETA, b, t - 3 + k, 1, c0, f);
-#pragma unroll
-                        for (int e = 0; e < 8; ++e) s[e] += cw[k][e] * f[e]; }
-                    *(v4u*)(XCB + (size_t)m * D + c0) = pack8(s);
-                }
-            } else {
-                for (int i = tid; i < NMETA * D; i += NWAVES * 64) { const int p = i >> 11, c = i & (D - 1); float s = conv_b[c];
-                    for (int k = 0; k < 4; ++k) { const int q = p - 3 + k; if (q >= 0) s += conv_w[k * D + c] * PROJMETA[(size_t)q * (2 * D) + D + c]; }
-                    XCMETA[i] = s; }
-            }
-        }
-        if (BOTH(2)) GRID_BAR();
-    }
-
-    if (IN(3)) {
-#ifndef MK_P3_MASK
-#define MK_P3_MASK 7
-#endif
-        if (MK_P3_MASK & 1) { pg8::Gemm g{DBUF, POOL_T, D, 512, 2}; pg8::StaticOrder S; S.init(MR, D, G, bx); EpiPool E{PROJ, pool_scale};
-          RUN_GEMM(EpiPool, g, S, E); }
-        if (MK_P3_MASK & 2) { int kg = 256; asm volatile("" : "+s"(kg));
-          pg8::Gemm g{XCB, GATE_T, D, kg, 2}; pg8::StaticOrder S; S.init(MR, 2 * D, G, bx); EpiGate E{PROJ, XCB, gate_a_b, gate_x_b, NLS, ACH, BCH};
-          RUN_GEMM(EpiGate, g, S, E); }
-        __syncthreads();
-        if (MK_P3_MASK & 4) for (int h = bx; h < 8; h += G) {
+        for (int t = bx; t < NCHUNK * 8; t += G) {
+            const int s = t & 7, chunk = t >> 3, g = s >> 1, b = chunk >> 6, tl0 = (chunk & 63) * 64;
+            { const int tt = tid;
+              if (g == 0) build_d<2>(PROJ, PROJMETA, lds, b, tl0, g, tt); else if (g == 1) build_d<4>(PROJ, PROJMETA, lds, b, tl0, g, tt);
+              else if (g == 2) build_d<8>(PROJ, PROJMETA, lds, b, tl0, g, tt); else build_d<16>(PROJ, PROJMETA, lds, b, tl0, g, tt);
+              build_xc(PROJ, PROJMETA, conv_w, conv_b, lds, b, tl0, s, tt); }
+            __syncthreads();
+            { const int wv = wave; mixer_wave(lds, POOL_T, GATE_T, PROJ, pool_scale, gate_a_b, gate_x_b, NLS, MBUF0, MBUF1, ACH, BCH, chunk, 256 * s + 32 * wv, wv, lane); }
+            __syncthreads();
+        }
+        for (int h = bx; h < 8; h += G) {
             LAS float* xs = (LAS float*)(lds + RING_OFF);
             LAS float* rg = (LAS float*)(lds + RING_OFF + 16384);
-            for (int i = tid; i < 16 * 256; i += NWAVES * 64) xs[i] = XCMETA[(size_t)(i >> 8) * D + 256 * h + (i & 255)];
+            for (int i = tid; i < 16 * 256; i += NWAVES * 64) { const int p = i >> 8, c = 256 * h + (i & 255); float sx = conv_b[c];
+                for (int k = 0; k < 4; ++k) { const int q = p - 3 + k; if (q >= 0) sx += conv_w[k * D + c] * PROJMETA[(size_t)q * (2 * D) + D + c]; }
+                xs[i] = sx; }
             __syncthreads();
             const int j = tid & 255, gate = tid >> 8;
             const float* W = (gate ? gate_x_w : gate_a_w) + (size_t)h * 65536;
@@ -675,52 +691,54 @@
 #pragma unroll
             for (int p = 0; p < 16; ++p) rg[(gate * 16 + p) * 256 + j] = sigm(a16[p]);
             __syncthreads();
-            if (tid < 256) { const int ch = 256 * h + tid; const float nl = NLS[ch]; float hh = 0.f;
-                for (int p = 0; p < 16; ++p) { const float r = rg[p * 256 + tid], ig = rg[(16 + p) * 256 + tid], la = nl * r, a = expf(la), mult = sqrtf(-expm1f(2.f * la));
-                    hh = a * hh + mult * ig * xs[p * 256 + tid]; }
+            if (tid < 256) { const int tt = tid; const int ch = 256 * h + tt; const float nl = NLS[ch]; float hh = 0.f;
+                for (int p = 0; p < 16; ++p) { const float r = rg[p * 256 + tt], ig = rg[(16 + p) * 256 + tt], la = nl * r, a = expf(la), mult = sqrtf(-expm1f(2.f * la));
+                    hh = a * hh + mult * ig * xs[p * 256 + tt]; }
                 HMETA[ch] = hh; }
             __syncthreads();
         }
-        if (BOTH(3)) GRID_BAR();
-    }
-
-    if (IN(4)) {
+        if (BOTH(2)) GRID_BAR();
+    }
+
+    if (IN(3)) {
         const int gid = bx * (NWAVES * 64) + tid;
         if (gid < BATCH * D) { const int b = gid >> 11, c = gid & (D - 1); float carry = HMETA[c];
 #pragma unroll 8
             for (int k = 0; k < 64; ++k) { const size_t o = (size_t)(b * 64 + k) * D + c; CARRY[o] = carry; carry = ACH[o] * carry + BCH[o]; } }
+        if (BOTH(3)) GRID_BAR();
+    }
+
+    if (IN(4)) {
+        const int gw = vcu * NWAVES + wave, NGW = G * NWAVES, ln = lane;
+        for (int m0 = 4 * gw; m0 < MR; m0 += 4 * NGW) {
+#pragma unroll
+            for (int r = 0; r < 4; ++r) { const int m = m0 + r; const float* cr = CARRY + (size_t)(m >> 6) * D;
+#pragma unroll
+                for (int q = 0; q < 4; ++q) { const int c = 512 * q + 8 * ln; float a0[8], a1[8], o[8];
+                    unpack8(*(const v4u*)(MBUF0 + (size_t)m * D + c), a0); unpack8(*(const v4u*)(MBUF1 + (size_t)m * D + c), a1);
+                    const f32x4 c0 = *(const f32x4*)(cr + c), c1 = *(const f32x4*)(cr + c + 4);
+#pragma unroll
+                    for (int e = 0; e < 8; ++e) o[e] = a0[e] + a1[e] * (e < 4 ? c0[e & 3] : c1[e & 3]);
+                    *(v4u*)(MBUF0 + (size_t)m * D + c) = pack8(o); } } }
         if (BOTH(4)) GRID_BAR();
     }
 
     if (IN(5)) {
-        const int gw = vcu * NWAVES + wave, NGW = G * NWAVES;
-        for (int m = gw; m < MR; m += NGW) { const bf16* rowp = PROJ + (size_t)m * PST; const float* cr = CARRY + (size_t)(m >> 6) * D;
-#pragma unroll
-            for (int q = 0; q < 4; ++q) { const int c = 512 * q + 8 * lane; float p1[8], gh[8], ga[8], o[8];
-                unpack8(*(const v4u*)(rowp + COL_SGP + c), p1); unpack8(*(const v4u*)(rowp + COL_VLRU + c), gh); unpack8(*(const v4u*)(rowp + COL_G + c), ga);
-                const f32x4 c0 = *(const f32x4*)(cr + c), c1 = *(const f32x4*)(cr + c + 4);
-#pragma unroll
-                for (int e = 0; e < 8; ++e) o[e] = p1[e] + gh[e] + ga[e] * (e < 4 ? c0[e & 3] : c1[e & 3]);
-                *(v4u*)(MERGED + (size_t)m * D + c) = pack8(o); } }
+        { pg8::Gemm g{MBUF0, WOUT_T, D, D, 1 << 30}; pg8::StaticOrder S; S.init(MR, D, G, bx); EpiH1 E{x, out, H1BF, ROWSS1};
+          RUN_GEMM(EpiH1, g, S, E); }
         if (BOTH(5)) GRID_BAR();
     }
-
     if (IN(6)) {
-        { pg8::Gemm g{MERGED, WOUT_T, D, D, 1 << 30}; pg8::StaticOrder S; S.init(MR, D, G, bx); EpiH1 E{x, out, H1BF, ROWSS1};
-          RUN_GEMM(EpiH1, g, S, E); }
+        REP(6) { pg8::Gemm g{H1BF, W1_T, D, D, 1 << 30}; pg8::StaticOrder S; S.init(MR, DFF, G, bx); EpiAct E{ACT, ROWSS1};
+          RUN_GEMM(EpiAct, g, S, E); }
         if (BOTH(6)) GRID_BAR();
     }
     if (IN(7)) {
-        { pg8::Gemm g{H1BF, W1_T, D, D, 1 << 30}; pg8::StaticOrder S; S.init(MR, DFF, G, bx); EpiAct E{ACT, ROWSS1};
-          RUN_GEMM(EpiAct, g, S, E); }
-        if (BOTH(7)) GRID_BAR();
-    }
-    if (IN(8)) {
         { pg8::Gemm g{ACT, W2_T, DFF, DFF, 1 << 30}; pg8::StaticOrder S; S.init(MR, D, G, bx); EpiOut E{out, ROWSS2};
           RUN_GEMM(EpiOut, g, S, E); }
-        if (BOTH(8)) GRID_BAR();
-    }
-    if (IN(9)) {
+        if (BOTH(7)) GRID_BAR();
+    }
+    if (IN(8)) {
         const int gw = vcu * NWAVES + wave, NGW = G * NWAVES;
         for (int m = gw; m < MR; m += NGW) { const float rs = rsqrtf(ROWSS2[m] * (1.f / D) + NORM_EPS); f32x4* orow = (f32x4*)(out + (size_t)m * D) + lane; const f32x4* gr = (const f32x4*)final_g + lane;
 #pragma unroll
```

New measurement: 1.172 ms. -6.7%, faster.
